# Performance work log

Hardware: AMD Instinct MI355X
Metric: run time of the kernel (lower is better)

## Reference

```python
"""Hybrid bidirectional encoder trunk, DEPTH consecutive layers.

Each layer: sandwich RMSNorm -> ONE combined input projection whose columns are
partitioned among four parallel head groups (A: differential attention, B: multi-head
latent attention, C: GQA with qk-RMSNorm and 2-D axial rotary, D: LongNet dilated
sliding-window attention) -> head-group outputs concatenated -> ONE output projection
-> post RMSNorm -> residual add; then sandwich-normed dense SwiGLU FFN. A T5 relative
position bias table (32 buckets, one column per head of A and D) is shared by all layers.
All mixers are bidirectional.

Inputs: x (BATCH, SEQ, D_MODEL) float32; per-layer weights stacked on a leading DEPTH axis.
Output: (BATCH, SEQ, D_MODEL).
"""
import math
import jax
import jax.numpy as jnp
from jax import lax
import numpy as np

D_MODEL = 2048
BATCH = 1
SEQ = 16384
DEPTH = 4

HEAD_DIM = 128
HEADS_PER_MIXER = D_MODEL // HEAD_DIM // 4
D_MIX = 4 * HEADS_PER_MIXER * HEAD_DIM
Q_BLOCK = 128
GRID_W = 64
NORM_EPS = 1e-6
ROPE_THETA = 10000.0

A_HEADS = HEADS_PER_MIXER
A_HALF = HEAD_DIM // 2
B_HEADS = HEADS_PER_MIXER
B_Q_RANK = 512
B_KV_RANK = 256
B_NOPE = 128
B_ROPE = 64
B_V = HEAD_DIM
C_HEADS = HEADS_PER_MIXER
C_KV_HEADS = C_HEADS // 2
D_HEADS = HEADS_PER_MIXER
D_PATTERNS = ((128, 1), (512, 4), (2048, 16))
D_PAD = max(w // 2 for w, _ in D_PATTERNS)

REL_BUCKETS = 32
REL_MAX_DIST = 1024
REL_HEADS = A_HEADS + D_HEADS

FFN_HIDDEN = -(-(8 * D_MODEL) // (3 * 256)) * 256

A_W = A_HEADS * HEAD_DIM
C_QW = C_HEADS * HEAD_DIM
C_KVW = C_KV_HEADS * HEAD_DIM
D_W = D_HEADS * HEAD_DIM
IN_SIZES = (A_W, A_W, A_W, B_Q_RANK, B_KV_RANK, B_ROPE, C_QW, C_KVW, C_KVW, D_W, D_W, D_W)
IN_COLS = sum(IN_SIZES)
SPLIT_POINTS = tuple(sum(IN_SIZES[:i + 1]) for i in range(len(IN_SIZES) - 1))


def _rmsnorm(x, g):
    xf = x.astype(jnp.float32)
    y = xf * lax.rsqrt(jnp.mean(xf * xf, axis=-1, keepdims=True) + NORM_EPS)
    return (y * g.astype(jnp.float32)).astype(x.dtype)


def _rope_cos_sin(pos, dim):
    inv = ROPE_THETA ** (-jnp.arange(0, dim, 2, dtype=jnp.float32) / dim)
    ang = pos.astype(jnp.float32)[:, None] * inv[None, :]
    return jnp.cos(ang), jnp.sin(ang)


def _apply_rope(x, cos, sin):
    half = x.shape[-1] // 2
    x1 = x[..., :half].astype(jnp.float32)
    x2 = x[..., half:].astype(jnp.float32)
    c = cos[None, :, None, :]
    s = sin[None, :, None, :]
    return jnp.concatenate([x1 * c - x2 * s, x2 * c + x1 * s], axis=-1).astype(x.dtype)


def _axial_rope(x, cos_r, sin_r, cos_c, sin_c):
    half = x.shape[-1] // 2
    return jnp.concatenate([_apply_rope(x[..., :half], cos_r, sin_r),
                            _apply_rope(x[..., half:], cos_c, sin_c)], axis=-1)


def _t5_bucket(rel):
    half = REL_BUCKETS // 2
    max_exact = half // 2
    ret = jnp.where(rel > 0, half, 0)
    n = jnp.abs(rel)
    nf = jnp.maximum(n, max_exact).astype(jnp.float32)
    large = max_exact + (jnp.log(nf / max_exact) / math.log(REL_MAX_DIST / max_exact)
                         * (half - max_exact)).astype(jnp.int32)
    large = jnp.minimum(large, half - 1)
    return ret + jnp.where(n < max_exact, n, large)


def _blocked_attention(q, k, v):
    b, s, hq, dq = q.shape
    hk = k.shape[2]
    g = hq // hk
    nb = s // Q_BLOCK
    scale = dq ** -0.5
    qblocks = jnp.swapaxes(q.reshape(b, nb, Q_BLOCK, hk, g, dq), 0, 1)

    def block(qb):
        logits = jnp.einsum('bqhgd,bkhd->bhgqk', qb, k).astype(jnp.float32) * scale
        p = jax.nn.softmax(logits, axis=-1)
        return jnp.einsum('bhgqk,bkhd->bqhgd', p.astype(v.dtype), v)

    o = lax.map(block, qblocks)
    return jnp.swapaxes(o, 0, 1).reshape(b, s, hq, v.shape[-1])


def _diff_attention(q, k, v, lam, bias_table):
    b, s = q.shape[0], q.shape[1]
    nb = s // Q_BLOCK
    scale = A_HALF ** -0.5
    kpos = jnp.arange(s, dtype=jnp.int32)
    qblocks = jnp.swapaxes(q.reshape(b, nb, Q_BLOCK, A_HEADS, 2, A_HALF), 0, 1)
    starts = jnp.arange(nb, dtype=jnp.int32) * Q_BLOCK

    def block(args):
        qb, start = args
        qpos = start + jnp.arange(Q_BLOCK, dtype=jnp.int32)
        bias = bias_table[_t5_bucket(kpos[None, :] - qpos[:, None])].astype(jnp.float32)
        logits = jnp.einsum('bqhmd,bkhmd->bmhqk', qb, k).astype(jnp.float32) * scale
        logits = logits + jnp.transpose(bias, (2, 0, 1))[None, None]
        p = jax.nn.softmax(logits, axis=-1)
        w = p[:, 0] - lam * p[:, 1]
        return jnp.einsum('bhqk,bkhd->bqhd', w.astype(v.dtype), v)

    o = lax.map(block, (qblocks, starts))
    return jnp.swapaxes(o, 0, 1).reshape(b, s, A_HEADS, HEAD_DIM)


def _dilated_offsets():
    rows = []
    for w, r in D_PATTERNS:
        n = (w // 2) // r
        rows.append(np.arange(-n, n + 1, dtype=np.int32) * r)
    return jnp.asarray(np.stack(rows))


def _dilated_attention(q, k, v, bias_table):
    b, s, h, d = q.shape
    nb = s // Q_BLOCK
    scale = d ** -0.5
    offs = _dilated_offsets()
    bias = jnp.transpose(bias_table[_t5_bucket(offs)], (0, 2, 1)).astype(jnp.float32)
    pad = ((0, 0), (D_PAD, D_PAD), (0, 0), (0, 0))
    kp = jnp.pad(k, pad)
    vp = jnp.pad(v, pad)
    qblocks = jnp.swapaxes(q.reshape(b, nb, Q_BLOCK, h, d), 0, 1)
    starts = jnp.arange(nb, dtype=jnp.int32) * Q_BLOCK

    def block(args):
        qb, start = args
        qpos = start + jnp.arange(Q_BLOCK, dtype=jnp.int32)
        kpos = qpos[:, None, None] + offs[None]
        valid = (kpos >= 0) & (kpos < s)
        kg = kp[:, kpos + D_PAD]
        vg = vp[:, kpos + D_PAD]
        logits = jnp.einsum('bqhd,bqpjhd->bqphj', qb, kg).astype(jnp.float32) * scale + bias[None, None]
        logits = jnp.where(valid[None, :, :, None, :], logits, -jnp.inf)
        lse = jax.nn.logsumexp(logits, axis=-1)
        p = jnp.exp(logits - lse[..., None])
        o = jnp.einsum('bqphj,bqpjhd->bqphd', p.astype(v.dtype), vg)
        alpha = jax.nn.softmax(lse, axis=2)
        return jnp.einsum('bqph,bqphd->bqhd', alpha.astype(v.dtype), o)

    o = lax.map(block, (qblocks, starts))
    return jnp.swapaxes(o, 0, 1).reshape(b, s, h, d)


def setup_inputs(seed: int = 0) -> dict:
    key = jax.random.key(seed)
    ks = jax.random.split(key, 18)
    f32 = jnp.float32

    def nrm(k, shape, scale):
        return jax.random.normal(k, shape, f32) * scale

    def gain(k, shape):
        return 1.0 + 0.02 * jax.random.normal(k, shape, f32)

    return {
        'x': nrm(ks[0], (BATCH, SEQ, D_MODEL), 1.0),
        'rel_bias': nrm(ks[1], (REL_BUCKETS, REL_HEADS), 0.5),
        'norm_mix_pre': gain(ks[2], (DEPTH, D_MODEL)),
        'norm_mix_post': gain(ks[3], (DEPTH, D_MODEL)),
        'norm_ffn_pre': gain(ks[4], (DEPTH, D_MODEL)),
        'norm_ffn_post': gain(ks[5], (DEPTH, D_MODEL)),
        'w_in': nrm(ks[6], (DEPTH, D_MODEL, IN_COLS), D_MODEL ** -0.5),
        'diff_lambda': nrm(ks[7], (DEPTH, 4, A_HALF), 0.1),
        'diff_subln': gain(ks[8], (DEPTH, HEAD_DIM)),
        'mla_q_norm': gain(ks[9], (DEPTH, B_Q_RANK)),
        'mla_kv_norm': gain(ks[10], (DEPTH, B_KV_RANK)),
        'mla_w_uq': nrm(ks[11], (DEPTH, B_Q_RANK, B_HEADS * (B_NOPE + B_ROPE)), B_Q_RANK ** -0.5),
        'mla_w_ukv': nrm(ks[12], (DEPTH, B_KV_RANK, B_HEADS * (B_NOPE + B_V)), B_KV_RANK ** -0.5),
        'gqa_q_norm': gain(ks[13], (DEPTH, HEAD_DIM)),
        'gqa_k_norm': gain(ks[14], (DEPTH, HEAD_DIM)),
        'w_out': nrm(ks[15], (DEPTH, D_MIX, D_MODEL), D_MIX ** -0.5),
        'w_gate_up': nrm(ks[16], (DEPTH, D_MODEL, 2 * FFN_HIDDEN), D_MODEL ** -0.5),
        'w_down': nrm(ks[17], (DEPTH, FFN_HIDDEN, D_MODEL), FFN_HIDDEN ** -0.5),
    }


def reference(x, rel_bias, norm_mix_pre, norm_mix_post, norm_ffn_pre, norm_ffn_post, w_in,
              diff_lambda, diff_subln, mla_q_norm, mla_kv_norm, mla_w_uq, mla_w_ukv,
              gqa_q_norm, gqa_k_norm, w_out, w_gate_up, w_down):
    b, s, _ = x.shape
    rows = s // GRID_W
    pos = jnp.arange(s, dtype=jnp.int32)
    row_idx = jnp.repeat(jnp.arange(rows, dtype=jnp.int32), GRID_W)
    col_idx = pos % GRID_W
    cos_1d, sin_1d = _rope_cos_sin(pos, B_ROPE)
    cos_r, sin_r = _rope_cos_sin(row_idx, HEAD_DIM // 2)
    cos_c, sin_c = _rope_cos_sin(col_idx, HEAD_DIM // 2)
    bias_a = rel_bias[:, :A_HEADS]
    bias_d = rel_bias[:, A_HEADS:]

    for l in range(DEPTH):
        h = _rmsnorm(x, norm_mix_pre[l])
        (a_q, a_k, a_v, b_cq, b_ckv, b_kpe, c_q, c_k, c_v, d_q, d_k, d_v) = jnp.split(
            h @ w_in[l], SPLIT_POINTS, axis=-1)

        lam_init = 0.8 - 0.6 * math.exp(-0.3 * l)
        lv = diff_lambda[l].astype(jnp.float32)
        lam = jnp.exp(jnp.sum(lv[0] * lv[1])) - jnp.exp(jnp.sum(lv[2] * lv[3])) + lam_init
        o_a = _diff_attention(a_q.reshape(b, s, A_HEADS, 2, A_HALF),
                              a_k.reshape(b, s, A_HEADS, 2, A_HALF),
                              a_v.reshape(b, s, A_HEADS, HEAD_DIM), lam, bias_a)
        o_a = _rmsnorm(o_a, diff_subln[l]) * (1.0 - lam_init)

        q_b = (_rmsnorm(b_cq, mla_q_norm[l]) @ mla_w_uq[l]).reshape(b, s, B_HEADS, B_NOPE + B_ROPE)
        kv_b = (_rmsnorm(b_ckv, mla_kv_norm[l]) @ mla_w_ukv[l]).reshape(b, s, B_HEADS, B_NOPE + B_V)
        q_b = jnp.concatenate([q_b[..., :B_NOPE], _apply_rope(q_b[..., B_NOPE:], cos_1d, sin_1d)], axis=-1)
        k_pe = jnp.broadcast_to(_apply_rope(b_kpe[:, :, None, :], cos_1d, sin_1d), (b, s, B_HEADS, B_ROPE))
        k_b = jnp.concatenate([kv_b[..., :B_NOPE], k_pe], axis=-1)
        o_b = _blocked_attention(q_b, k_b, kv_b[..., B_NOPE:])

        q_c = _axial_rope(_rmsnorm(c_q.reshape(b, s, C_HEADS, HEAD_DIM), gqa_q_norm[l]), cos_r, sin_r, cos_c, sin_c)
        k_c = _axial_rope(_rmsnorm(c_k.reshape(b, s, C_KV_HEADS, HEAD_DIM), gqa_k_norm[l]), cos_r, sin_r, cos_c, sin_c)
        o_c = _blocked_attention(q_c, k_c, c_v.reshape(b, s, C_KV_HEADS, HEAD_DIM))

        o_d = _dilated_attention(d_q.reshape(b, s, D_HEADS, HEAD_DIM),
                                 d_k.reshape(b, s, D_HEADS, HEAD_DIM),
                                 d_v.reshape(b, s, D_HEADS, HEAD_DIM), bias_d)

        mix = jnp.concatenate([o_a, o_b, o_c, o_d], axis=2).reshape(b, s, D_MIX)
        x = x + _rmsnorm(mix @ w_out[l], norm_mix_post[l])

        h = _rmsnorm(x, norm_ffn_pre[l])
        gate, up = jnp.split(h @ w_gate_up[l], 2, axis=-1)
        x = x + _rmsnorm((jax.nn.silu(gate) * up) @ w_down[l], norm_ffn_post[l])
    return x
```

## Files before the change

### kernel.hip

```cpp
#include <hip/hip_runtime.h>
#include <hip/hip_cooperative_groups.h>
#include <cstdio>
#include <cstdint>
namespace cg = cooperative_groups;

#ifndef MK_MULTI
#define MK_MULTI 0
#endif
#ifndef MK_PHMASK
#define MK_PHMASK 0xFFFFF
#endif
#define PHON(k) constexpr (((MK_PHMASK) >> (k)) & 1)

typedef unsigned short bf16_t;
typedef short bf16x8 __attribute__((ext_vector_type(8)));
typedef short s16x4 __attribute__((ext_vector_type(4)));
typedef float f32x2 __attribute__((ext_vector_type(2)));
typedef float f32x4 __attribute__((ext_vector_type(4)));
typedef float f32x16 __attribute__((ext_vector_type(16)));
typedef unsigned u32x2 __attribute__((ext_vector_type(2)));
typedef unsigned u32x4 __attribute__((ext_vector_type(4)));
#define LAS __attribute__((address_space(3)))

constexpr int S = 16384, DM = 2048, DEPTH = 4, NPROJ = 4928, LDP = 5120, FF = 5632, NGU = 2 * FF;
constexpr float EPS = 1e-6f;
constexpr int C_AQ = 0, C_AK = 512, C_AV = 1024, C_BCQ = 1536, C_BCKV = 2048, C_BKPE = 2304, C_CQ = 2368, C_CK = 2880, C_CV = 3136, C_DQ = 3392, C_DK = 3904, C_DV = 4416;
constexpr int TOFF = 1408, TBLN = 2824;

constexpr size_t MiB = 1u << 20;
constexpr size_t WS_PAR = 0, WS_TBLA = 1 * MiB, WS_TBLD = 1 * MiB + 65536, WS_COS = 2 * MiB, WS_SIN = 4 * MiB;
constexpr size_t WS_W = 8 * MiB, LW = 96 * MiB;
constexpr size_t W_IN = 0, W_UQ = 20 * MiB, W_UKV = 21 * MiB, W_OUT = 22 * MiB, W_GU = 30 * MiB, W_D = 74 * MiB;
constexpr size_t WS_H = 392 * MiB, WS_PROJ = 456 * MiB, WS_CQN = 616 * MiB, WS_CKVN = 632 * MiB, WS_KPE = 640 * MiB, WS_QC = 642 * MiB, WS_KC = 658 * MiB;
constexpr size_t WS_QB = 666 * MiB, WS_KVB = 690 * MiB, WS_MIX = 722 * MiB, WS_Y = 786 * MiB, WS_HID = 914 * MiB, WS_TMP = 1090 * MiB, WS_END = 1122 * MiB;

constexpr int LDS_BYTES = 147456;

__device__ __forceinline__ float bf2f(unsigned short b) { return __uint_as_float(((unsigned)b) << 16); }
__device__ __forceinline__ unsigned f2bf(float f) { unsigned u = __float_as_uint(f); return (u + 0x7fffu + ((u >> 16) & 1u)) >> 16; }
__device__ __forceinline__ unsigned pk2(float lo, float hi) { return f2bf(lo) | (f2bf(hi) << 16); }
__device__ __forceinline__ unsigned cvt_pk_bf16(float lo, float hi) { unsigned r; asm volatile("v_cvt_pk_bf16_f32 %0, %1, %2" : "=v"(r) : "v"(lo), "v"(hi)); return r; }
__device__ __forceinline__ float wave_sum(float v) {
#pragma unroll
    for (int o = 1; o < 64; o <<= 1) v += __shfl_xor(v, o);
    return v;
}

namespace pg8 {
constexpr int BM = 256, BK = 64, HALF = 128, HTB = HALF * BK * 2, STAGE_BYTES = 8 * HTB, NXCD = 8, WGM = 8;
__host__ __device__ __forceinline__ int lds_byte(int r, int c) { const int st = (r >> 4) * 2 + (c >> 5), rr = r & 15, cc = c & 31, ob = rr * 64 + cc * 2; return st * 1024 + (ob ^ (((ob >> 9) & 1) << 5)); }
__host__ __device__ __forceinline__ void stage_rc(int b, int& R, int& C) { const int st = b / 1024, sb = b % 1024, swz = sb ^ (((sb >> 9) & 1) << 5); R = (st >> 1) * 16 + swz / 64; C = (st & 1) * 32 + (swz % 64) / 2; }
__host__ __device__ __forceinline__ int perm32(int rho) { const int n = rho >> 4, i = rho & 15; return 8 * (i >> 2) + 4 * n + (i & 3); }

struct Unit { int pm, pn; };
struct Gemm { const bf16_t* A; const bf16_t* Bt; int M, N, K; };

struct StaticOrder {
    int nM, nN, nwg, G, c;
    __host__ __device__ void init(int M, int N, int G_, int c_) { nM = M / BM; nN = N / BM; nwg = nM * nN; G = G_; c = c_; }
    __host__ __device__ bool next(int i, Unit& u) const {
        const long L = (long)i * G + c; if (L >= nwg) return false;
        int wgid = (int)L; { const int q = nwg / NXCD, r = nwg % NXCD, xcd = wgid % NXCD, off = wgid / NXCD; wgid = (xcd < r ? xcd * (q + 1) : r * (q + 1) + (xcd - r) * q) + off; }
        const int nig = WGM * nN, gid = wgid / nig, fm = gid * WGM, gsz = (nM - fm) < WGM ? (nM - fm) : WGM;
        u.pm = fm + ((wgid % nig) % gsz); u.pn = (wgid % nig) / gsz; return true;
    }
    __device__ __forceinline__ void a_ready(const Unit&) const {}
    __device__ __forceinline__ void done(const Unit&) const {}
};

struct EpiBf16 {
    static constexpr bool PERM = true, AFTER_DRAIN = false;
    bf16_t* O; int ldc;
    __device__ __forceinline__ void operator()(const f32x4 (&acc)[2][2][4][2], const Unit& u, int wr, int wc, int fr, int fq) const {
        const int row0 = u.pm * BM + wr * 64 + fr; const int col0 = u.pn * BM + wc * 32 + 8 * fq;
#pragma unroll
        for (int ai = 0; ai < 2; ++ai)
#pragma unroll
            for (int m = 0; m < 4; ++m) { bf16_t* rowp = O + (size_t)(row0 + ai * HALF + m * 16) * ldc + col0;
#pragma unroll
                for (int bj = 0; bj < 2; ++bj) { const f32x4 v0 = acc[ai][bj][m][0], v1 = acc[ai][bj][m][1];
                    u32x4 w; w.x = cvt_pk_bf16(v0[0], v0[1]); w.y = cvt_pk_bf16(v0[2], v0[3]); w.z = cvt_pk_bf16(v1[0], v1[1]); w.w = cvt_pk_bf16(v1[2], v1[3]);
                    *(u32x4*)(rowp + bj * HALF) = w; } }
    }
};
struct EpiF32 {
    static constexpr bool PERM = false, AFTER_DRAIN = false;
    float* O; int ldc;
    __device__ __forceinline__ void operator()(const f32x4 (&acc)[2][2][4][2], const Unit& u, int wr, int wc, int fr, int fq) const {
        const int row0 = u.pm * BM + wr * 64 + fr; const int col0 = u.pn * BM + wc * 32 + 4 * fq;
#pragma unroll
        for (int ai = 0; ai < 2; ++ai)
#pragma unroll
            for (int m = 0; m < 4; ++m) { float* rowp = O + (size_t)(row0 + ai * HALF + m * 16) * ldc + col0;
#pragma unroll
                for (int bj = 0; bj < 2; ++bj)
#pragma unroll
                    for (int n = 0; n < 2; ++n) *(f32x4*)(rowp + bj * HALF + n * 16) = acc[ai][bj][m][n]; }
    }
};
__device__ __forceinline__ float silu_mul(float g, float u) {
    const float e = __builtin_amdgcn_exp2f(-g * 1.4426950408889634f);
    return g * __builtin_amdgcn_rcpf(1.0f + e) * u;
}
struct EpiSwiGLU {
    static constexpr bool PERM = true, AFTER_DRAIN = false;
    bf16_t* O; int ldc;
    __device__ __forceinline__ void operator()(const f32x4 (&acc)[2][2][4][2], const Unit& u, int wr, int wc, int fr, int fq) const {
        const int row0 = u.pm * BM + wr * 64 + fr; const int col0 = u.pn * HALF + wc * 32 + 8 * fq;
#pragma unroll
        for (int ai = 0; ai < 2; ++ai)
#pragma unroll
            for (int m = 0; m < 4; ++m) { bf16_t* rowp = O + (size_t)(row0 + ai * HALF + m * 16) * ldc + col0;
                const f32x4 g0 = acc[ai][0][m][0], g1 = acc[ai][0][m][1], u0 = acc[ai][1][m][0], u1 = acc[ai][1][m][1];
                u32x4 w; w.x = cvt_pk_bf16(silu_mul(g0[0], u0[0]), silu_mul(g0[1], u0[1])); w.y = cvt_pk_bf16(silu_mul(g0[2], u0[2]), silu_mul(g0[3], u0[3]));
                w.z = cvt_pk_bf16(silu_mul(g1[0], u1[0]), silu_mul(g1[1], u1[1])); w.w = cvt_pk_bf16(silu_mul(g1[2], u1[2]), silu_mul(g1[3], u1[3]));
                *(u32x4*)rowp = w; }
    }
};

template <class Epi, class Sched, bool ALIGN_EPI = false, bool SP2 = false>
__device__ __forceinline__ void gemm_phase(LAS unsigned char* lds, const Gemm g, const Sched& S, const Epi& E) {
    int tid_ = threadIdx.x; asm volatile("" : "+v"(tid_));
    const int tid = tid_, wid = __builtin_amdgcn_readfirstlane(tid >> 6), lane = tid & 63, wr = wid >> 2, wc = wid & 3, fr = lane & 15, fq = lane >> 4;
    int K_ = g.K; asm volatile("" : "+s"(K_));
    const int K = K_, nt = K / BK;
    unsigned voffA[2], voffB[2];
#pragma unroll
    for (int i = 0; i < 2; ++i) { int R, C; stage_rc(tid * 16 + i * 8192, R, C); const int Rb = Epi::PERM ? ((R & ~31) + perm32(R & 31)) : R;
        voffA[i] = (unsigned)(R * K + C) * 2u; voffB[i] = (unsigned)(Rb * K + C) * 2u; }
    const size_t kstep = (size_t)(BK * 2);
    const size_t hstep = (size_t)HALF * K * 2;
    const size_t tstep = 2 * hstep;
    const unsigned ldsw = (unsigned)wid * 1024u;
    const int aoff = lds_byte(wr * 64 + fr, fq * 8), boff = lds_byte(wc * 32 + fr, fq * 8);
#define PG8_SA(b, h) (((b) * 2 + (h)) * HTB)
#define PG8_SB(b, h) ((4 + (b) * 2 + (h)) * HTB)
#define PG8_STAGE(bufoff, gbase, voff) do { _Pragma("unroll") for (int _i = 0; _i < 2; ++_i) \
        __builtin_amdgcn_global_load_lds((const unsigned*)((const char*)(gbase) + (voff)[_i]), (LAS unsigned*)(lds + (bufoff) + ldsw + _i * 8192), 16, 0, 0); } while (0)
#define PG8_LDA(dst, b, h) do { _Pragma("unroll") for (int m = 0; m < 4; ++m) _Pragma("unroll") for (int k = 0; k < 2; ++k) dst[m][k] = *(const LAS bf16x8*)(lds + PG8_SA(b, h) + aoff + m * 2048 + k * 1024); } while (0)
#define PG8_LDB(dst, b, h) do { _Pragma("unroll") for (int n = 0; n < 2; ++n) _Pragma("unroll") for (int k = 0; k < 2; ++k) dst[n][k] = *(const LAS bf16x8*)(lds + PG8_SB(b, h) + boff + n * 2048 + k * 1024); } while (0)
#define PG8_MMA(ai, bj, At, Bt) do { __builtin_amdgcn_s_setprio(1); _Pragma("unroll") for (int m = 0; m < 4; ++m) _Pragma("unroll") for (int n = 0; n < 2; ++n) _Pragma("unroll") for (int k = 0; k < 2; ++k) \
        acc[ai][bj][m][n] = __builtin_amdgcn_mfma_f32_16x16x32_bf16(Bt[n][k], At[m][k], acc[ai][bj][m][n], 0, 0, 0); __builtin_amdgcn_s_setprio(0); } while (0)
#define PG8_WAIT_V(n) asm volatile("s_waitcnt vmcnt(" #n ")" ::: "memory")
#define PG8_WAIT_L(n) asm volatile("s_waitcnt lgkmcnt(" #n ")" ::: "memory")
#define PG8_BAR __builtin_amdgcn_s_barrier()
#define PG8_SCHED __builtin_amdgcn_sched_barrier(0)
    Unit cur, nxt; int ui = 0;
    if (!S.next(0, cur)) return;
    f32x4 acc[2][2][4][2];
#pragma unroll
    for (int a = 0; a < 2; ++a)
#pragma unroll
        for (int b = 0; b < 2; ++b)
#pragma unroll
            for (int m = 0; m < 4; ++m)
#pragma unroll
                for (int n = 0; n < 2; ++n) acc[a][b][m][n] = (f32x4){0.f, 0.f, 0.f, 0.f};
    bf16x8 At[4][2], B0[2][2], B1[2][2];
    const char* cA = (const char*)g.A + (size_t)cur.pm * tstep; const char* cB = (const char*)g.Bt + (size_t)cur.pn * tstep;
    S.a_ready(cur);
    if constexpr (SP2) {
        PG8_STAGE(PG8_SB(0, 0), cB, voffB); PG8_STAGE(PG8_SB(0, 1), cB + hstep, voffB); PG8_STAGE(PG8_SA(0, 0), cA, voffA); PG8_STAGE(PG8_SA(0, 1), cA + hstep, voffA);
        if (wr == 1) PG8_BAR;
        PG8_WAIT_V(2); PG8_BAR;
        PG8_STAGE(PG8_SB(1, 0), cB + kstep, voffB); PG8_STAGE(PG8_SA(1, 0), cA + kstep, voffA); PG8_STAGE(PG8_SB(1, 1), cB + hstep + kstep, voffB);
        PG8_WAIT_V(6); PG8_BAR;
    } else {
        PG8_STAGE(PG8_SB(0, 0), cB, voffB); PG8_STAGE(PG8_SA(0, 0), cA, voffA); PG8_STAGE(PG8_SB(0, 1), cB + hstep, voffB); PG8_STAGE(PG8_SA(0, 1), cA + hstep, voffA);
        if (wr == 1) PG8_BAR;
        PG8_WAIT_V(4); PG8_BAR;
        PG8_STAGE(PG8_SB(1, 0), cB + kstep, voffB); PG8_STAGE(PG8_SA(1, 0), cA + kstep, voffA); PG8_STAGE(PG8_SB(1, 1), cB + hstep + kstep, voffB);
        PG8_WAIT_V(6); PG8_BAR;
    }
    for (;;) {
        const bool has_next = S.next(ui + 1, nxt);
        const char* nA = has_next ? (const char*)g.A + (size_t)nxt.pm * tstep : cA; const char* nB = has_next ? (const char*)g.Bt + (size_t)nxt.pn * tstep : cB;
        for (int t = 0; t < nt; t += 2) {
            const bool last = (t == nt - 2);
            const char* a1 = cA + (size_t)(t + 1) * kstep;
            const char* a2 = last ? nA : cA + (size_t)(t + 2) * kstep; const char* b2 = last ? nB : cB + (size_t)(t + 2) * kstep;
            const char* a3 = a2 + kstep; const char* b3 = b2 + kstep;
            if (last && has_next) S.a_ready(nxt);
            if constexpr (SP2) {
            PG8_LDB(B0, 0, 0); PG8_LDB(B1, 0, 1); PG8_SCHED; PG8_LDA(At, 0, 0); PG8_STAGE(PG8_SA(1, 1), a1 + hstep, voffA);
            PG8_WAIT_V(8); PG8_WAIT_L(0); PG8_BAR; PG8_MMA(0, 0, At, B0); PG8_MMA(0, 1, At, B1); PG8_BAR; PG8_SCHED;
            PG8_LDA(At, 0, 1); PG8_STAGE(PG8_SB(0, 0), b2, voffB); PG8_STAGE(PG8_SB(0, 1), b2 + hstep, voffB); PG8_STAGE(PG8_SA(0, 0), a2, voffA);
            PG8_WAIT_V(8); PG8_WAIT_L(0); PG8_BAR; PG8_MMA(1, 0, At, B0); PG8_MMA(1, 1, At, B1); PG8_BAR; PG8_SCHED;
            PG8_LDB(B0, 1, 0); PG8_LDB(B1, 1, 1); PG8_SCHED; PG8_LDA(At, 1, 0); PG8_STAGE(PG8_SA(0, 1), a2 + hstep, voffA);
            PG8_WAIT_V(8); PG8_WAIT_L(0); PG8_BAR; PG8_MMA(0, 0, At, B0); PG8_MMA(0, 1, At, B1); PG8_BAR; PG8_SCHED;
            PG8_LDA(At, 1, 1); PG8_STAGE(PG8_SB(1, 0), b3, voffB); PG8_STAGE(PG8_SB(1, 1), b3 + hstep, voffB); PG8_STAGE(PG8_SA(1, 0), a3, voffA);
            PG8_WAIT_V(8); PG8_WAIT_L(0); PG8_BAR; PG8_MMA(1, 0, At, B0); PG8_MMA(1, 1, At, B1); PG8_BAR; PG8_SCHED;
            } else {
            PG8_LDB(B0, 0, 0); PG8_SCHED; PG8_LDA(At, 0, 0); PG8_STAGE(PG8_SA(1, 1), a1 + hstep, voffA);
            PG8_WAIT_L(8); PG8_BAR; PG8_WAIT_L(0); PG8_MMA(0, 0, At, B0); PG8_BAR; PG8_SCHED;
            PG8_LDB(B1, 0, 1); PG8_STAGE(PG8_SB(0, 0), b2, voffB);
            PG8_BAR; PG8_WAIT_L(0); PG8_MMA(0, 1, At, B1); PG8_BAR;
            PG8_LDA(At, 0, 1); PG8_STAGE(PG8_SA(0, 0), a2, voffA);
            PG8_BAR; PG8_WAIT_L(0); PG8_MMA(1, 0, At, B0); PG8_BAR; PG8_SCHED;
            PG8_STAGE(PG8_SB(0, 1), b2 + hstep, voffB);
            PG8_WAIT_V(6); PG8_BAR; PG8_MMA(1, 1, At, B1); PG8_BAR;
            PG8_LDB(B0, 1, 0); PG8_SCHED; PG8_LDA(At, 1, 0); PG8_STAGE(PG8_SA(0, 1), a2 + hstep, voffA);
            PG8_WAIT_L(8); PG8_BAR; PG8_WAIT_L(0); PG8_MMA(0, 0, At, B0); PG8_BAR; PG8_SCHED;
            PG8_LDB(B1, 1, 1); PG8_STAGE(PG8_SB(1, 0), b3, voffB);
            PG8_BAR; PG8_WAIT_L(0); PG8_MMA(0, 1, At, B1); PG8_BAR;
            PG8_LDA(At, 1, 1); PG8_STAGE(PG8_SA(1, 0), a3, voffA);
            PG8_BAR; PG8_WAIT_L(0); PG8_MMA(1, 0, At, B0); PG8_BAR; PG8_SCHED;
            PG8_STAGE(PG8_SB(1, 1), b3 + hstep, voffB);
            PG8_WAIT_V(6); PG8_BAR; PG8_MMA(1, 1, At, B1); PG8_BAR;
            }
        }
        if constexpr (ALIGN_EPI) { if (wr == 0) PG8_BAR; }
        if constexpr (!Epi::AFTER_DRAIN) { E(acc, cur, wr, wc, fr, fq); S.done(cur); }
        if (!has_next) break;
#pragma unroll
        for (int a = 0; a < 2; ++a)
#pragma unroll
            for (int b = 0; b < 2; ++b)
#pragma unroll
                for (int m = 0; m < 4; ++m)
#pragma unroll
                    for (int n = 0; n < 2; ++n) acc[a][b][m][n] = (f32x4){0.f, 0.f, 0.f, 0.f};
        cur = nxt; cA = nA; cB = nB; ++ui;
        if constexpr (ALIGN_EPI) { if (wr == 1) PG8_BAR; }
    }
    PG8_WAIT_V(0);
    if constexpr (!ALIGN_EPI) { if (wr == 0) PG8_BAR; }
    PG8_BAR;
#undef PG8_SA
#undef PG8_SB
#undef PG8_STAGE
#undef PG8_LDA
#undef PG8_LDB
#undef PG8_MMA
#undef PG8_WAIT_V
#undef PG8_WAIT_L
#undef PG8_BAR
#undef PG8_SCHED
}
}

namespace att {
constexpr int NW = 8, QBLK = 32, KVBLK = 64;
constexpr int SHM_V = KVBLK * 128 * 2;
#define SBAR() __builtin_amdgcn_sched_barrier(0)
__device__ __forceinline__ int crow(int r, int hi) { return (r & 3) + 8 * (r >> 2) + 4 * hi; }
__device__ __forceinline__ unsigned cvtpk(float lo, float hi) { unsigned r; asm volatile("v_cvt_pk_bf16_f32 %0, %1, %2" : "=v"(r) : "v"(lo), "v"(hi)); return r; }

__device__ __forceinline__ void partialSM(f32x16& p0, f32x16& p1, float& m_reg, float& mn, float& alpha, const float C, const float thr_raw, const float cb) {
  float pmax = p0[0];
#pragma unroll
  for (int r = 1; r < 16; ++r) pmax = fmaxf(pmax, p0[r]);
#pragma unroll
  for (int r = 0; r < 16; ++r) pmax = fmaxf(pmax, p1[r]);
  { auto rr = __builtin_amdgcn_permlane32_swap(__float_as_uint(pmax), __float_as_uint(pmax), false, false);
    pmax = fmaxf(__uint_as_float(rr[0]), __uint_as_float(rr[1])); }
  pmax += cb;
  if (__builtin_expect(__all(pmax - m_reg <= thr_raw), 1)) { mn = m_reg; alpha = 1.f; }
  else { mn = fmaxf(m_reg, pmax); alpha = __builtin_amdgcn_exp2f((m_reg - mn) * C); m_reg = mn; }
  const float mnC = (cb - mn) * C;
#pragma unroll
  for (int r = 0; r < 16; ++r) p0[r] = fmaf(p0[r], C, mnC);
#pragma unroll
  for (int r = 0; r < 16; ++r) p1[r] = fmaf(p1[r], C, mnC);
#pragma unroll
  for (int r = 0; r < 16; ++r) p0[r] = __builtin_amdgcn_exp2f(p0[r]);
}
__device__ __forceinline__ void finishSM(f32x16& p0, f32x16& p1, float alpha, float& l_reg, bf16x8& pa0, bf16x8& pa1, bf16x8& pa2, bf16x8& pa3) {
#pragma unroll
  for (int r = 0; r < 16; ++r) p1[r] = __builtin_amdgcn_exp2f(p1[r]);
  float ps = 0;
#pragma unroll
  for (int r = 0; r < 16; ++r) ps += p0[r];
#pragma unroll
  for (int r = 0; r < 16; ++r) ps += p1[r];
  { auto rr = __builtin_amdgcn_permlane32_swap(__float_as_uint(ps), __float_as_uint(ps), false, false);
    ps = __uint_as_float(rr[0]) + __uint_as_float(rr[1]); }
  l_reg = l_reg * alpha + ps;
#define PK4(P, BASE, OUT) do { unsigned a0 = cvtpk(P[BASE + 0], P[BASE + 1]), a1 = cvtpk(P[BASE + 2], P[BASE + 3]);   \
    unsigned b0 = cvtpk(P[BASE + 4], P[BASE + 5]), b1 = cvtpk(P[BASE + 6], P[BASE + 7]);                              \
    auto r0 = __builtin_amdgcn_permlane32_swap(a0, b0, false, false); auto r1 = __builtin_amdgcn_permlane32_swap(a1, b1, false, false); \
    u32x4 w = {r0[0], r1[0], r0[1], r1[1]}; OUT = *reinterpret_cast<bf16x8*>(&w); } while (0)
  PK4(p0, 0, pa0); PK4(p0, 8, pa1); PK4(p1, 0, pa2); PK4(p1, 8, pa3);
#undef PK4
}
template <int NDQ, int NQL>
__device__ __forceinline__ void qkt(f32x16& p0, f32x16& p1, const char* Ks, const bf16x8* qr, const char* qls, int r32, int hi) {
  constexpr int ROWB = NDQ * 32, NQR = NDQ - NQL;
  p0 = f32x16{}; p1 = f32x16{};
#pragma unroll
  for (int d0 = 0; d0 < NDQ; ++d0) { const int cb = (d0 * 16 + hi * 8) * 2;
    bf16x8 b0 = *reinterpret_cast<const bf16x8*>(Ks + r32 * ROWB + (cb ^ ((r32 & 7) << 4)));
    bf16x8 b1 = *reinterpret_cast<const bf16x8*>(Ks + (32 + r32) * ROWB + (cb ^ ((r32 & 7) << 4)));
    bf16x8 q;
    if constexpr (NQL > 0) { if (d0 < NQR) q = qr[d0 < NQR ? d0 : 0]; else q = *reinterpret_cast<const bf16x8*>(qls + (d0 - NQR) * 1024); }
    else q = qr[d0];
    p0 = __builtin_amdgcn_mfma_f32_32x32x16_bf16(b0, q, p0, 0, 0, 0);
    p1 = __builtin_amdgcn_mfma_f32_32x32x16_bf16(b1, q, p1, 0, 0, 0); }
}
__device__ __forceinline__ int v_st(int k, int c) { const int kk = (k & ~0xC) | ((k & 4) << 1) | ((k & 8) >> 1); return ((kk >> 3) * 4 + (c >> 5)) * 512 + ((kk & 7) * 32 + (c & 31)) * 2; }
__device__ __forceinline__ int v_rd_base(int lane) { return ((lane & 3) << 3) | (((lane >> 2) & 3) << 6) | (((lane >> 4) & 1) << 5) | (((lane >> 5) & 1) << 8); }
constexpr int v_rd_off(int d0, int ks, int half) { return d0 * 512 + ks * 4096 + half * 2048; }
template <int OFF> __device__ __forceinline__ s16x4 tr_read(int vb) {
  s16x4 r; asm volatile("ds_read_b64_tr_b16 %0, %1 offset:%2" : "=&v"(r) : "v"(vb), "i"(OFF) : "memory"); return r;
}
template <int D0> __device__ __forceinline__ void pv_one(f32x16& od, int vb, bf16x8 pa0, bf16x8 pa1, bf16x8 pa2, bf16x8 pa3) {
  const s16x4 l0 = tr_read<v_rd_off(D0, 0, 0)>(vb), h0 = tr_read<v_rd_off(D0, 0, 1)>(vb), l1 = tr_read<v_rd_off(D0, 1, 0)>(vb), h1 = tr_read<v_rd_off(D0, 1, 1)>(vb);
  const s16x4 l2 = tr_read<v_rd_off(D0, 2, 0)>(vb), h2 = tr_read<v_rd_off(D0, 2, 1)>(vb), l3 = tr_read<v_rd_off(D0, 3, 0)>(vb), h3 = tr_read<v_rd_off(D0, 3, 1)>(vb);
  asm volatile("s_waitcnt lgkmcnt(0)" ::: "memory"); SBAR();
#define PK(L, H) (bf16x8){L[0], L[1], L[2], L[3], H[0], H[1], H[2], H[3]}
  od = __builtin_amdgcn_mfma_f32_32x32x16_bf16(pa0, PK(l0, h0), od, 0, 0, 0);
  od = __builtin_amdgcn_mfma_f32_32x32x16_bf16(pa1, PK(l1, h1), od, 0, 0, 0);
  od = __builtin_amdgcn_mfma_f32_32x32x16_bf16(pa2, PK(l2, h2), od, 0, 0, 0);
  od = __builtin_amdgcn_mfma_f32_32x32x16_bf16(pa3, PK(l3, h3), od, 0, 0, 0);
#undef PK
}
__device__ __forceinline__ void pv_d0(f32x16* o, int vb, bf16x8 pa0, bf16x8 pa1, bf16x8 pa2, bf16x8 pa3) {
  pv_one<0>(o[0], vb, pa0, pa1, pa2, pa3); pv_one<1>(o[1], vb, pa0, pa1, pa2, pa3); pv_one<2>(o[2], vb, pa0, pa1, pa2, pa3); pv_one<3>(o[3], vb, pa0, pa1, pa2, pa3);
}

constexpr int LDS_K_OFF = 2 * SHM_V, LDS_WS_OFF = LDS_K_OFF + 2 * 12 * 2048, LDS_TBL_OFF = LDS_WS_OFF + NW * 64 * 4, LDS_Q_OFF = LDS_TBL_OFF + ((TBLN * 4 + 15) / 16) * 16;
static_assert(LDS_Q_OFF + NW * 4096 <= 131072, "attention LDS map");

template <int NDQ, int BIAS, int EPI, int SDEPTH, int NQL = 0>
__device__ __forceinline__ void attn_unit(const bf16_t* __restrict__ Qb, int ldq, const bf16_t* __restrict__ Kh, int ldk, const bf16_t* __restrict__ K2, int ldk2,
                                          const bf16_t* __restrict__ Vh, int ldv, int kbeg, int nkeys, int q0, const float* __restrict__ tblg, float cb_lo, float cb_hi,
                                          float C, float thr_raw, bf16_t* __restrict__ Obf, int ldo, float* __restrict__ tmp, float lam, const float* __restrict__ subln, float post, char* lds) {
  constexpr int ROWB = NDQ * 32, SHM_K = 64 * ROWB;
  int tid_ = threadIdx.x; asm volatile("" : "+v"(tid_));
  const int tid = tid_, wid = tid >> 6, lane = tid & 63, r32 = lane & 31, hi = lane >> 5;
  char* V_lds = lds; char* K_lds = lds + LDS_K_OFF;
  float* ws = (float*)(lds + LDS_WS_OFF) + wid * 64; float* li_l = ws; float* al_l = ws + 32;
  float* tbl_l = (float*)(lds + LDS_TBL_OFF);
  __syncthreads();
  if constexpr (BIAS) { for (int i = tid; i < TBLN; i += 512) tbl_l[i] = tblg[i]; }
  float m_reg = -1e30f, l_reg = 0; f32x16 o[4] = {}; bf16x8 qr[NDQ - NQL];
  const bf16_t* Qw = Qb + (long)(wid * QBLK + r32) * ldq + hi * 8;
  char* qls = lds + LDS_Q_OFF + wid * 4096 + lane * 16;
#pragma unroll
  for (int d0 = 0; d0 < NDQ - NQL; ++d0) qr[d0] = *reinterpret_cast<const bf16x8*>(Qw + d0 * 16);
#pragma unroll
  for (int d0 = NDQ - NQL; d0 < NDQ; ++d0) *reinterpret_cast<bf16x8*>(qls + (d0 - (NDQ - NQL)) * 1024) = *reinterpret_cast<const bf16x8*>(Qw + d0 * 16);
  const int sr = tid >> 4, sc = (tid & 15) * 8, vst0 = v_st(sr, sc), vst1 = v_st(32 + sr, sc);
  const int sr8 = tid >> 3, sc8 = (tid & 7) * 8;
  const int vb0 = (int)(uintptr_t)V_lds + v_rd_base(lane);
  const int qlane = q0 + wid * QBLK + r32;
  struct { bf16x8 vs0, vs1, ks0, ks1, ks2; } sr_[SDEPTH];
#define KSWZ(row, colB) ((row) * ROWB + ((colB) ^ (((row) & 7) << 4)))
#define SLOAD(i, k0) do { sr_[i].vs0 = *reinterpret_cast<const bf16x8*>(&Vh[(long)((k0) + sr) * ldv + sc]); sr_[i].vs1 = *reinterpret_cast<const bf16x8*>(&Vh[(long)((k0) + 32 + sr) * ldv + sc]); \
    if constexpr (NDQ == 4) { sr_[i].ks0 = *reinterpret_cast<const bf16x8*>(&Kh[(long)((k0) + sr8) * ldk + sc8]); } \
    else { sr_[i].ks0 = *reinterpret_cast<const bf16x8*>(&Kh[(long)((k0) + sr) * ldk + sc]); sr_[i].ks1 = *reinterpret_cast<const bf16x8*>(&Kh[(long)((k0) + 32 + sr) * ldk + sc]); \
      if constexpr (NDQ == 12) { sr_[i].ks2 = *reinterpret_cast<const bf16x8*>(&K2[(long)((k0) + sr8) * ldk2 + sc8]); } } } while (0)
#define SWRITE(b, i) do { *(bf16x8*)(V_lds + (b) * SHM_V + vst0) = sr_[i].vs0; *(bf16x8*)(V_lds + (b) * SHM_V + vst1) = sr_[i].vs1; \
    if constexpr (NDQ == 4) { *(bf16x8*)(K_lds + (b) * SHM_K + KSWZ(sr8, sc8 * 2)) = sr_[i].ks0; } \
    else { *(bf16x8*)(K_lds + (b) * SHM_K + KSWZ(sr, sc * 2)) = sr_[i].ks0; *(bf16x8*)(K_lds + (b) * SHM_K + KSWZ(32 + sr, sc * 2)) = sr_[i].ks1; \
      if constexpr (NDQ == 12) { *(bf16x8*)(K_lds + (b) * SHM_K + KSWZ(sr8, 256 + sc8 * 2)) = sr_[i].ks2; } } } while (0)
#define SWAIT() do { if constexpr (SDEPTH == 2) { if constexpr (NDQ == 4) asm volatile("s_waitcnt vmcnt(3)" ::: "memory"); else if constexpr (NDQ == 8) asm volatile("s_waitcnt vmcnt(4)" ::: "memory"); else asm volatile("s_waitcnt vmcnt(5)" ::: "memory"); } \
    else asm volatile("s_waitcnt vmcnt(0)" ::: "memory"); } while (0)
#define RESC(a) do { if (__any((a) < 1.f)) { if (hi == 0) al_l[r32] = (a); asm volatile("s_waitcnt lgkmcnt(0)" ::: "memory"); \
    _Pragma("unroll") for (int d = 0; d < 4; ++d) _Pragma("unroll") for (int r = 0; r < 16; ++r) o[d][r] *= al_l[crow(r, hi)]; } } while (0)
#define BIASADD(P0, P1, kt0, CB) do { CB = 0.f; if constexpr (BIAS) { const int dlo_ = (kt0) - q0 - 255, dhi_ = (kt0) + 63 - q0; \
    if (dlo_ >= 1024) CB = cb_hi; else if (dhi_ <= -1024) CB = cb_lo; \
    else { const float* tb_ = tbl_l + ((kt0) - qlane + TOFF + 4 * hi); \
      _Pragma("unroll") for (int r = 0; r < 16; ++r) { P0[r] += tb_[(r & 3) + 8 * (r >> 2)]; P1[r] += tb_[32 + (r & 3) + 8 * (r >> 2)]; } } } } while (0)
  f32x16 pA0, pA1, pB0, pB1; float mnA, mnB, alA, alB, cbA, cbB; bf16x8 pa0, pa1, pa2, pa3; const int NT = nkeys / KVBLK;
  constexpr int SE = 0, SO = SDEPTH - 1;
  SLOAD(SE, kbeg); asm volatile("s_waitcnt vmcnt(0)" ::: "memory"); SWRITE(0, SE); __syncthreads();
  qkt<NDQ, NQL>(pA0, pA1, K_lds, qr, qls, r32, hi); BIASADD(pA0, pA1, kbeg, cbA); partialSM(pA0, pA1, m_reg, mnA, alA, C, thr_raw, cbA);
  SLOAD(SO, kbeg + KVBLK); if constexpr (SDEPTH == 2) { if (2 < NT) SLOAD(SE, kbeg + 2 * KVBLK); }
  SWAIT(); SWRITE(1, SO); __syncthreads();
  for (int j = 1; j + 1 < NT; j += 2) {
    SBAR(); qkt<NDQ, NQL>(pB0, pB1, K_lds + SHM_K, qr, qls, r32, hi);
    finishSM(pA0, pA1, alA, l_reg, pa0, pa1, pa2, pa3); SBAR();
    SLOAD(SO, kbeg + (j + SDEPTH) * KVBLK); SBAR();
    pv_d0(o, vb0, pa0, pa1, pa2, pa3); BIASADD(pB0, pB1, kbeg + j * KVBLK, cbB); partialSM(pB0, pB1, m_reg, mnB, alB, C, thr_raw, cbB);
    __syncthreads(); SWAIT(); SWRITE(0, SE);
    RESC(alB); __syncthreads();
    SBAR(); qkt<NDQ, NQL>(pA0, pA1, K_lds, qr, qls, r32, hi);
    finishSM(pB0, pB1, alB, l_reg, pa0, pa1, pa2, pa3); SBAR();
    if (SDEPTH == 1 || j + 3 < NT) SLOAD(SE, kbeg + (j + 1 + SDEPTH) * KVBLK); SBAR();
    pv_d0(o, vb0 + (int)SHM_V, pa0, pa1, pa2, pa3); BIASADD(pA0, pA1, kbeg + (j + 1) * KVBLK, cbA); partialSM(pA0, pA1, m_reg, mnA, alA, C, thr_raw, cbA);
    __syncthreads(); SWAIT(); SWRITE(1, SO);
    RESC(alA); __syncthreads();
  }
  SBAR(); qkt<NDQ, NQL>(pB0, pB1, K_lds + SHM_K, qr, qls, r32, hi);
  finishSM(pA0, pA1, alA, l_reg, pa0, pa1, pa2, pa3); SBAR();
  pv_d0(o, vb0, pa0, pa1, pa2, pa3); BIASADD(pB0, pB1, kbeg + (NT - 1) * KVBLK, cbB); partialSM(pB0, pB1, m_reg, mnB, alB, C, thr_raw, cbB);
  __syncthreads(); RESC(alB);
  finishSM(pB0, pB1, alB, l_reg, pa0, pa1, pa2, pa3); SBAR();
  pv_d0(o, vb0 + (int)SHM_V, pa0, pa1, pa2, pa3);
  if (hi == 0) li_l[r32] = l_reg; asm volatile("s_waitcnt lgkmcnt(0)" ::: "memory");
  float rli[16];
#pragma unroll
  for (int r = 0; r < 16; ++r) rli[r] = __builtin_amdgcn_rcpf(li_l[crow(r, hi)]);
  if constexpr (EPI == 0) {
    bf16_t* Ow = Obf + (long)(wid * QBLK) * ldo;
#pragma unroll
    for (int r = 0; r < 16; ++r) { const int orow = crow(r, hi);
#pragma unroll
      for (int d0 = 0; d0 < 4; ++d0) Ow[(long)orow * ldo + d0 * 32 + r32] = (bf16_t)f2bf(o[d0][r] * rli[r]); }
  } else if constexpr (EPI == 1) {
    float* Tw = tmp + (wid * QBLK) * 128;
#pragma unroll
    for (int r = 0; r < 16; ++r) { const int orow = crow(r, hi);
#pragma unroll
      for (int d0 = 0; d0 < 4; ++d0) Tw[orow * 128 + d0 * 32 + r32] = o[d0][r] * rli[r]; }
  } else {
    const float* Tw = tmp + (wid * QBLK) * 128; bf16_t* Ow = Obf + (long)(wid * QBLK) * ldo;
    float sg[4];
#pragma unroll
    for (int d0 = 0; d0 < 4; ++d0) sg[d0] = subln[d0 * 32 + r32] * post;
#pragma unroll
    for (int r = 0; r < 16; ++r) { const int orow = crow(r, hi); float v[4]; float ss = 0.f;
#pragma unroll
      for (int d0 = 0; d0 < 4; ++d0) { v[d0] = Tw[orow * 128 + d0 * 32 + r32] - lam * (o[d0][r] * rli[r]); ss += v[d0] * v[d0]; }
      ss += __shfl_xor(ss, 1); ss += __shfl_xor(ss, 2); ss += __shfl_xor(ss, 4); ss += __shfl_xor(ss, 8); ss += __shfl_xor(ss, 16);
      const float rs = rsqrtf(ss * (1.0f / 128.0f) + EPS);
#pragma unroll
      for (int d0 = 0; d0 < 4; ++d0) Ow[(long)orow * ldo + d0 * 32 + r32] = (bf16_t)f2bf(v[d0] * rs * sg[d0]); }
  }
#undef KSWZ
#undef SLOAD
#undef SWRITE
#undef SWAIT
#undef RESC
#undef BIASADD
}
}

__device__ __forceinline__ void transpose_item(const float* __restrict__ W, int K, int N, bf16_t* __restrict__ WT, int k0, int n0, int drow0, LAS float* scr, int lane) {
#pragma unroll 8
    for (int i = 0; i < 32; ++i) { const int kk = 2 * i + (lane >> 5); scr[kk * 33 + (lane & 31)] = W[(size_t)(k0 + kk) * N + n0 + (lane & 31)]; }
    asm volatile("s_waitcnt lgkmcnt(0)" ::: "memory");
    const int c = lane & 7;
#pragma unroll
    for (int j = 0; j < 4; ++j) { const int n = (lane >> 3) + 8 * j; const LAS float* s = scr + (8 * c) * 33 + n;
        u32x4 o; o.x = pk2(s[0 * 33], s[1 * 33]); o.y = pk2(s[2 * 33], s[3 * 33]); o.z = pk2(s[4 * 33], s[5 * 33]); o.w = pk2(s[6 * 33], s[7 * 33]);
        *(u32x4*)(WT + (size_t)(drow0 + n) * K + k0 + 8 * c) = o; }
    asm volatile("s_waitcnt lgkmcnt(0)" ::: "memory");
}
template <int MODE>
__device__ __forceinline__ void transpose_matrix(const float* __restrict__ W, int K, int N, bf16_t* __restrict__ WT, LAS float* scr, int lane, int gw, int NGW) {
    const int nblk = N / 32, nitems = (K / 64) * nblk;
    for (int it = gw; it < nitems; it += NGW) { const int kb = it / nblk, nb = it % nblk, n0 = 32 * nb; int drow0 = n0;
        if (MODE == 1) { const int c = n0 < FF ? n0 : n0 - FF; drow0 = 256 * (c / 128) + (c % 128) + (n0 < FF ? 0 : 128); }
        transpose_item(W, K, N, WT, 64 * kb, n0, drow0, scr, lane); }
}
__device__ __forceinline__ int t5_bucket(int d) {
    const int ret = d > 0 ? 16 : 0; const int n = d < 0 ? -d : d;
    if (n < 8) return ret + n;
    const float v = logf((float)n / 8.0f) / 4.852030263919617f * 8.0f;
    int large = 8 + (int)v; if (large > 15) large = 15;
    return ret + large;
}
__device__ __forceinline__ void norm_row(const float* __restrict__ xrow, const float* __restrict__ g, bf16_t* __restrict__ hrow, int lane) {
    f32x4 v[8]; float ss = 0.f;
#pragma unroll
    for (int j = 0; j < 8; ++j) { v[j] = ((const f32x4*)xrow)[lane + 64 * j]; ss += (v[j].x * v[j].x + v[j].y * v[j].y) + (v[j].z * v[j].z + v[j].w * v[j].w); }
    const float rs = rsqrtf(wave_sum(ss) * (1.0f / DM) + EPS);
#pragma unroll
    for (int j = 0; j < 8; ++j) { const f32x4 gg = ((const f32x4*)g)[lane + 64 * j];
        u32x2 w; w.x = pk2(v[j].x * rs * gg.x, v[j].y * rs * gg.y); w.y = pk2(v[j].z * rs * gg.z, v[j].w * rs * gg.w); ((u32x2*)hrow)[lane + 64 * j] = w; }
}
__device__ __forceinline__ void norm_add_row(const float* __restrict__ yrow, const float* __restrict__ xirow, float* __restrict__ xorow, const float* __restrict__ gpost,
                                             const float* __restrict__ gpre, bf16_t* __restrict__ hrow, int lane) {
    f32x4 v[8]; float ss = 0.f;
#pragma unroll
    for (int j = 0; j < 8; ++j) { v[j] = ((const f32x4*)yrow)[lane + 64 * j]; ss += (v[j].x * v[j].x + v[j].y * v[j].y) + (v[j].z * v[j].z + v[j].w * v[j].w); }
    const float rs = rsqrtf(wave_sum(ss) * (1.0f / DM) + EPS);
    float ss2 = 0.f;
#pragma unroll
    for (int j = 0; j < 8; ++j) { const f32x4 gg = ((const f32x4*)gpost)[lane + 64 * j]; const f32x4 xx = ((const f32x4*)xirow)[lane + 64 * j];
        v[j] = xx + v[j] * rs * gg; ((f32x4*)xorow)[lane + 64 * j] = v[j];
        ss2 += (v[j].x * v[j].x + v[j].y * v[j].y) + (v[j].z * v[j].z + v[j].w * v[j].w); }
    if (gpre) {
        const float rs2 = rsqrtf(wave_sum(ss2) * (1.0f / DM) + EPS);
#pragma unroll
        for (int j = 0; j < 8; ++j) { const f32x4 gg = ((const f32x4*)gpre)[lane + 64 * j];
            u32x2 w; w.x = pk2(v[j].x * rs2 * gg.x, v[j].y * rs2 * gg.y); w.y = pk2(v[j].z * rs2 * gg.z, v[j].w * rs2 * gg.w); ((u32x2*)hrow)[lane + 64 * j] = w; }
    }
}

__device__ __forceinline__ void head_norm_axial(const bf16_t* __restrict__ src, bf16_t* __restrict__ dst, const float* __restrict__ g, const float* __restrict__ COS, const float* __restrict__ SIN, int row, int t) {
    float v[8];
#pragma unroll
    for (int s = 0; s < 4; ++s) { const unsigned w = *(const unsigned*)(src + 32 * s + 2 * t); v[2 * s] = bf2f((unsigned short)(w & 0xffff)); v[2 * s + 1] = bf2f((unsigned short)(w >> 16)); }
    float ss = 0.f;
#pragma unroll
    for (int i = 0; i < 8; ++i) ss += v[i] * v[i];
    ss += __shfl_xor(ss, 1); ss += __shfl_xor(ss, 2); ss += __shfl_xor(ss, 4); ss += __shfl_xor(ss, 8);
    const float rs = rsqrtf(ss * (1.0f / 128.0f) + EPS);
#pragma unroll
    for (int s = 0; s < 4; ++s) { v[2 * s] *= rs * g[32 * s + 2 * t]; v[2 * s + 1] *= rs * g[32 * s + 2 * t + 1]; }
    const int pr = row >> 6, pc = row & 63;
    float o[8];
#pragma unroll
    for (int e = 0; e < 2; ++e) { const int i = 2 * t + e;
        { const float c = COS[pr * 32 + i], s = SIN[pr * 32 + i]; const float x1 = v[e], x2 = v[2 + e]; o[e] = x1 * c - x2 * s; o[2 + e] = x2 * c + x1 * s; }
        { const float c = COS[pc * 32 + i], s = SIN[pc * 32 + i]; const float x1 = v[4 + e], x2 = v[6 + e]; o[4 + e] = x1 * c - x2 * s; o[6 + e] = x2 * c + x1 * s; } }
#pragma unroll
    for (int s = 0; s < 4; ++s) *(unsigned*)(dst + 32 * s + 2 * t) = pk2(o[2 * s], o[2 * s + 1]);
}

struct Args { const float* in[18]; float* out; unsigned char* ws; int ph_lo, ph_hi; };

__global__ void __launch_bounds__(512, 2) mega_fwd(Args args) {
    extern __shared__ __attribute__((aligned(16))) unsigned char lds[];
    const int G = gridDim.x, bid = blockIdx.x, NGW = G * 8;
    typedef const __attribute__((address_space(4))) Args* KArgP;
    LAS unsigned char* ldsl = (LAS unsigned char*)lds;
#define x_in (kap->in[0])
#define rel_bias (kap->in[1])
#define norm_mix_pre (kap->in[2])
#define norm_mix_post (kap->in[3])
#define norm_ffn_pre (kap->in[4])
#define norm_ffn_post (kap->in[5])
#define w_in (kap->in[6])
#define diff_lambda (kap->in[7])
#define diff_subln (kap->in[8])
#define mla_q_norm (kap->in[9])
#define mla_kv_norm (kap->in[10])
#define mla_w_uq (kap->in[11])
#define mla_w_ukv (kap->in[12])
#define gqa_q_norm (kap->in[13])
#define gqa_k_norm (kap->in[14])
#define w_out (kap->in[15])
#define w_gate_up (kap->in[16])
#define w_down (kap->in[17])
#define xres (kap->out)
#define ws (kap->ws)
#define PAR ((float*)(ws + WS_PAR))
#define TBLA ((float*)(ws + WS_TBLA))
#define TBLD ((float*)(ws + WS_TBLD))
#define COS ((float*)(ws + WS_COS))
#define SIN ((float*)(ws + WS_SIN))
#define H ((bf16_t*)(ws + WS_H))
#define PROJ ((bf16_t*)(ws + WS_PROJ))
#define CQN ((bf16_t*)(ws + WS_CQN))
#define CKVN ((bf16_t*)(ws + WS_CKVN))
#define KPE ((bf16_t*)(ws + WS_KPE))
#define QC ((bf16_t*)(ws + WS_QC))
#define KC ((bf16_t*)(ws + WS_KC))
#define QB ((bf16_t*)(ws + WS_QB))
#define KVB ((bf16_t*)(ws + WS_KVB))
#define MIX ((bf16_t*)(ws + WS_MIX))
#define Y ((float*)(ws + WS_Y))
#define HID ((bf16_t*)(ws + WS_HID))
#define TMP ((float*)(ws + WS_TMP))
#define wl (ws + WS_W + (size_t)l * LW)

    const int lo = args.ph_lo, hi_ph = args.ph_hi; int ph = 0;
#define PH_BEGIN if (ph >= lo && ph < hi_ph) { KArgP kap = (KArgP)__builtin_amdgcn_kernarg_segment_ptr(); asm volatile("" : "+s"(kap)); \
    int tid_ = threadIdx.x; asm volatile("" : "+v"(tid_)); const int tid = tid_, lane = tid & 63, wave = __builtin_amdgcn_readfirstlane(tid >> 6), gw = bid * 8 + wave; (void)lane; (void)gw;
#define PH_END } if (ph >= lo && ph + 1 < hi_ph) { cg::this_grid().sync(); } ++ph;

    PH_BEGIN
    if PHON(0) {
        LAS float* scr = (LAS float*)(ldsl + wave * 16384);
        for (int l = 0; l < DEPTH; ++l) {
            transpose_matrix<0>(w_in + (size_t)l * DM * NPROJ, DM, NPROJ, (bf16_t*)(wl + W_IN), scr, lane, gw, NGW);
            transpose_matrix<0>(mla_w_uq + (size_t)l * 512 * 768, 512, 768, (bf16_t*)(wl + W_UQ), scr, lane, gw, NGW);
            transpose_matrix<0>(mla_w_ukv + (size_t)l * 256 * 1024, 256, 1024, (bf16_t*)(wl + W_UKV), scr, lane, gw, NGW);
            transpose_matrix<0>(w_out + (size_t)l * DM * DM, DM, DM, (bf16_t*)(wl + W_OUT), scr, lane, gw, NGW);
            transpose_matrix<1>(w_gate_up + (size_t)l * DM * NGU, DM, NGU, (bf16_t*)(wl + W_GU), scr, lane, gw, NGW);
            transpose_matrix<0>(w_down + (size_t)l * FF * DM, FF, DM, (bf16_t*)(wl + W_D), scr, lane, gw, NGW);
            { u32x4* z = (u32x4*)((bf16_t*)(wl + W_IN) + (size_t)NPROJ * DM); const int n16 = (LDP - NPROJ) * DM * 2 / 16;
              for (int i = bid * 512 + tid; i < n16; i += G * 512) z[i] = (u32x4){0u, 0u, 0u, 0u}; }
        }
        const int gt = bid * 512 + tid, NT_ = G * 512;
        for (int i = gt; i < 4 * TBLN; i += NT_) { const int h = i / TBLN, d = (i % TBLN) - TOFF; const int b = t5_bucket(d);
            TBLA[i] = rel_bias[b * 8 + h] * 8.0f;
            const int n = d < 0 ? -d : d; int mult = (n <= 64 ? 1 : 0) + (((n & 3) == 0 && n <= 256) ? 1 : 0) + (((n & 15) == 0 && n <= 1024) ? 1 : 0);
            TBLD[i] = mult ? (rel_bias[b * 8 + 4 + h] + logf((float)mult)) * 11.313708498984761f : -1e30f; }
        for (int i = gt; i < S * 32; i += NT_) { const int pos = i >> 5, f = i & 31;
            const float inv = (float)pow(10000.0, -(double)(2 * f) / 64.0); const float ang = (float)pos * inv;
            COS[i] = (float)cos((double)ang); SIN[i] = (float)sin((double)ang); }
        if (bid == 0 && tid < DEPTH) { const float* lv = diff_lambda + tid * 256; float s1 = 0.f, s2 = 0.f;
            for (int i = 0; i < 64; ++i) { s1 += lv[i] * lv[64 + i]; s2 += lv[128 + i] * lv[192 + i]; }
            const float lam_init = 0.8f - 0.6f * expf(-0.3f * (float)tid);
            PAR[tid] = expf(s1) - expf(s2) + lam_init; PAR[4 + tid] = lam_init; }
        for (int row = gw; row < S; row += NGW) norm_row(x_in + (size_t)row * DM, norm_mix_pre, H + (size_t)row * DM, lane);
    }
    PH_END

    for (int l = 0; l < DEPTH; ++l) {
        PH_BEGIN
        if PHON(1) { pg8::Gemm g{H, (const bf16_t*)(wl + W_IN), S, LDP, DM}; pg8::StaticOrder So; So.init(S, LDP, G, bid);
          pg8::EpiBf16 E{PROJ, LDP};
          pg8::gemm_phase<pg8::EpiBf16, pg8::StaticOrder, true, true>(ldsl, g, So, E); }
        PH_END
        PH_BEGIN
        if PHON(2) for (int row = gw; row < S; row += NGW) {
            const bf16_t* pr = PROJ + (size_t)row * LDP;
            { const u32x4 raw = *(const u32x4*)(pr + C_BCQ + lane * 8); float v[8];
              v[0] = __uint_as_float(raw.x << 16); v[1] = __uint_as_float(raw.x & 0xffff0000u); v[2] = __uint_as_float(raw.y << 16); v[3] = __uint_as_float(raw.y & 0xffff0000u);
              v[4] = __uint_as_float(raw.z << 16); v[5] = __uint_as_float(raw.z & 0xffff0000u); v[6] = __uint_as_float(raw.w << 16); v[7] = __uint_as_float(raw.w & 0xffff0000u);
              float ss = 0.f;
#pragma unroll
              for (int i = 0; i < 8; ++i) ss += v[i] * v[i];
              const float rs = rsqrtf(wave_sum(ss) * (1.0f / 512.0f) + EPS);
              const f32x4 g0 = *(const f32x4*)(mla_q_norm + l * 512 + lane * 8), g1 = *(const f32x4*)(mla_q_norm + l * 512 + lane * 8 + 4);
              u32x4 w; w.x = pk2(v[0] * rs * g0.x, v[1] * rs * g0.y); w.y = pk2(v[2] * rs * g0.z, v[3] * rs * g0.w); w.z = pk2(v[4] * rs * g1.x, v[5] * rs * g1.y); w.w = pk2(v[6] * rs * g1.z, v[7] * rs * g1.w);
              *(u32x4*)(CQN + (size_t)row * 512 + lane * 8) = w; }
            { const u32x2 raw = *(const u32x2*)(pr + C_BCKV + lane * 4); float v[4];
              v[0] = __uint_as_float(raw.x << 16); v[1] = __uint_as_float(raw.x & 0xffff0000u); v[2] = __uint_as_float(raw.y << 16); v[3] = __uint_as_float(raw.y & 0xffff0000u);
              float ss = v[0] * v[0] + v[1] * v[1] + v[2] * v[2] + v[3] * v[3];
              const float rs = rsqrtf(wave_sum(ss) * (1.0f / 256.0f) + EPS);
              const f32x4 g0 = *(const f32x4*)(mla_kv_norm + l * 256 + lane * 4);
              u32x2 w; w.x = pk2(v[0] * rs * g0.x, v[1] * rs * g0.y); w.y = pk2(v[2] * rs * g0.z, v[3] * rs * g0.w);
              *(u32x2*)(CKVN + (size_t)row * 256 + lane * 4) = w; }
            if (lane < 32) { const float x1 = bf2f(pr[C_BKPE + lane]), x2 = bf2f(pr[C_BKPE + 32 + lane]); const float c = COS[row * 32 + lane], s = SIN[row * 32 + lane];
              KPE[(size_t)row * 64 + lane] = (bf16_t)f2bf(x1 * c - x2 * s); KPE[(size_t)row * 64 + 32 + lane] = (bf16_t)f2bf(x2 * c + x1 * s); }
            { const int hd = lane >> 4, t = lane & 15;
              head_norm_axial(pr + C_CQ + hd * 128, QC + (size_t)row * 512 + hd * 128, gqa_q_norm + l * 128, COS, SIN, row, t);
              const int hk = hd & 1;
              if (lane < 32) head_norm_axial(pr + C_CK + hk * 128, KC + (size_t)row * 256 + hk * 128, gqa_k_norm + l * 128, COS, SIN, row, t); }
        }
        PH_END
        PH_BEGIN
        if PHON(3) { pg8::Gemm g{CQN, (const bf16_t*)(wl + W_UQ), S, 768, 512}; pg8::StaticOrder So; So.init(S, 768, G, bid);
          pg8::EpiBf16 E{QB, 768};
          pg8::gemm_phase<pg8::EpiBf16, pg8::StaticOrder, true, true>(ldsl, g, So, E); }
        if PHON(4) { pg8::Gemm g{CKVN, (const bf16_t*)(wl + W_UKV), S, 1024, 256}; pg8::StaticOrder So; So.init(S, 1024, G, bid);
          pg8::EpiBf16 E{KVB, 1024};
          pg8::gemm_phase<pg8::EpiBf16, pg8::StaticOrder, true, true>(ldsl, g, So, E); }
        PH_END
        PH_BEGIN
        if PHON(5) for (int row = gw; row < S; row += NGW) {
#pragma unroll
            for (int e = 0; e < 2; ++e) { const int p = lane + 64 * e, hd = p >> 5, i = p & 31; bf16_t* q = QB + (size_t)row * 768 + hd * 192 + 128 + i;
                const float x1 = bf2f(q[0]), x2 = bf2f(q[32]); const float c = COS[row * 32 + i], s = SIN[row * 32 + i];
                q[0] = (bf16_t)f2bf(x1 * c - x2 * s); q[32] = (bf16_t)f2bf(x2 * c + x1 * s); }
        }
        PH_END
        PH_BEGIN
        {
            const float lam = PAR[l], lam_init = PAR[4 + l];
            const float L2E = 1.4426950408889634f;
            if PHON(6) for (int u = bid; u < 256; u += G) { const int xq = u & 7, hd = xq & 3, qb = (u >> 3) + 32 * (xq >> 2), q0 = qb * 256;
                { const float sc = 0.125f; float* tmpu = TMP + (size_t)u * 256 * 128;
                  const float cb_lo = rel_bias[15 * 8 + hd] * 8.0f, cb_hi = rel_bias[31 * 8 + hd] * 8.0f;
                  att::attn_unit<4, 1, 1, 1>(PROJ + (size_t)q0 * LDP + C_AQ + hd * 128, LDP, PROJ + C_AK + hd * 128, LDP, nullptr, 0, PROJ + C_AV + hd * 128, LDP,
                                           0, S, q0, TBLA + hd * TBLN, cb_lo, cb_hi, sc * L2E, 8.0f / sc, nullptr, 0, tmpu, 0.f, nullptr, 0.f, (char*)lds);
                  att::attn_unit<4, 1, 2, 1>(PROJ + (size_t)q0 * LDP + C_AQ + hd * 128 + 64, LDP, PROJ + C_AK + hd * 128 + 64, LDP, nullptr, 0, PROJ + C_AV + hd * 128, LDP,
                                           0, S, q0, TBLA + hd * TBLN, cb_lo, cb_hi, sc * L2E, 8.0f / sc, MIX + (size_t)q0 * DM + hd * 128, DM, tmpu, lam, diff_subln + l * 128, 1.0f - lam_init, (char*)lds); }
            }
            if PHON(7) for (int u = bid; u < 256; u += G) { const int xq = u & 7, hd = xq & 3, qb = (u >> 3) + 32 * (xq >> 2), q0 = qb * 256;
                { const float sc = 0.07216878364870322f;
                  att::attn_unit<12, 0, 0, 1, 4>(QB + (size_t)q0 * 768 + hd * 192, 768, KVB + hd * 256, 1024, KPE, 64, KVB + hd * 256 + 128, 1024,
                                            0, S, q0, nullptr, 0.f, 0.f, sc * L2E, 8.0f / sc, MIX + (size_t)q0 * DM + 512 + hd * 128, DM, nullptr, 0.f, nullptr, 0.f, (char*)lds); }
            }
            if PHON(8) for (int u = bid; u < 256; u += G) { const int xq = u & 7, hd = xq & 3, qb = (u >> 3) + 32 * (xq >> 2), q0 = qb * 256;
                { const float sc = 0.08838834764831845f;
                  att::attn_unit<8, 0, 0, 1>(QC + (size_t)q0 * 512 + hd * 128, 512, KC + (hd >> 1) * 128, 256, nullptr, 0, PROJ + C_CV + (hd >> 1) * 128, LDP,
                                           0, S, q0, nullptr, 0.f, 0.f, sc * L2E, 8.0f / sc, MIX + (size_t)q0 * DM + 1024 + hd * 128, DM, nullptr, 0.f, nullptr, 0.f, (char*)lds); }
            }
            if PHON(9) for (int u = bid; u < 256; u += G) { const int xq = u & 7, hd = xq & 3, qb = (u >> 3) + 32 * (xq >> 2), q0 = qb * 256;
                { const float sc = 0.08838834764831845f;
                  const int kb = q0 - 1024 < 0 ? 0 : q0 - 1024, ke = q0 + 256 + 1024 > S ? S : q0 + 256 + 1024;
                  att::attn_unit<8, 1, 0, 1>(PROJ + (size_t)q0 * LDP + C_DQ + hd * 128, LDP, PROJ + C_DK + hd * 128, LDP, nullptr, 0, PROJ + C_DV + hd * 128, LDP,
                                           kb, ke - kb, q0, TBLD + hd * TBLN, 0.f, 0.f, sc * L2E, 8.0f / sc, MIX + (size_t)q0 * DM + 1536 + hd * 128, DM, nullptr, 0.f, nullptr, 0.f, (char*)lds); }
            }
            __syncthreads();
        }
        PH_END
        PH_BEGIN
        if PHON(10) { pg8::Gemm g{MIX, (const bf16_t*)(wl + W_OUT), S, DM, DM}; pg8::StaticOrder So; So.init(S, DM, G, bid);
          pg8::EpiF32 E{Y, DM};
          pg8::gemm_phase<pg8::EpiF32, pg8::StaticOrder, true, true>(ldsl, g, So, E); }
        PH_END
        PH_BEGIN
        if PHON(11) for (int row = gw; row < S; row += NGW)
            norm_add_row(Y + (size_t)row * DM, (l == 0 ? x_in : xres) + (size_t)row * DM, xres + (size_t)row * DM, norm_mix_post + l * DM, norm_ffn_pre + l * DM, H + (size_t)row * DM, lane);
        PH_END
        PH_BEGIN
        if PHON(12) { pg8::Gemm g{H, (const bf16_t*)(wl + W_GU), S, NGU, DM}; pg8::StaticOrder So; So.init(S, NGU, G, bid);
          pg8::EpiSwiGLU E{HID, FF};
          pg8::gemm_phase<pg8::EpiSwiGLU, pg8::StaticOrder, true, true>(ldsl, g, So, E); }
        PH_END
        PH_BEGIN
        if PHON(13) { pg8::Gemm g{HID, (const bf16_t*)(wl + W_D), S, DM, FF}; pg8::StaticOrder So; So.init(S, DM, G, bid);
          pg8::EpiF32 E{Y, DM};
          pg8::gemm_phase<pg8::EpiF32, pg8::StaticOrder, true, true>(ldsl, g, So, E); }
        PH_END
        PH_BEGIN
        if PHON(14) for (int row = gw; row < S; row += NGW)
            norm_add_row(Y + (size_t)row * DM, xres + (size_t)row * DM, xres + (size_t)row * DM, norm_ffn_post + l * DM, (l + 1 < DEPTH) ? norm_mix_pre + (l + 1) * DM : nullptr, H + (size_t)row * DM, lane);
        PH_END
    }
#undef PH_BEGIN
#undef PH_END
}
#undef x_in
#undef rel_bias
#undef norm_mix_pre
#undef norm_mix_post
#undef norm_ffn_pre
#undef norm_ffn_post
#undef w_in
#undef diff_lambda
#undef diff_subln
#undef mla_q_norm
#undef mla_kv_norm
#undef mla_w_uq
#undef mla_w_ukv
#undef gqa_q_norm
#undef gqa_k_norm
#undef w_out
#undef w_gate_up
#undef w_down
#undef xres
#undef ws
#undef PAR
#undef TBLA
#undef TBLD
#undef COS
#undef SIN
#undef H
#undef PROJ
#undef CQN
#undef CKVN
#undef KPE
#undef QC
#undef KC
#undef QB
#undef KVB
#undef MIX
#undef Y
#undef HID
#undef TMP
#undef wl

constexpr int N_PHASES = 1 + DEPTH * 10;

extern "C" void kernel_launch(void* const* d_in, const int* in_sizes, int n_in, void* d_out, int out_size, void* d_ws, size_t ws_size, hipStream_t stream) {
    static int grid = 0;
    if (grid == 0) {
        if (n_in != 18 || in_sizes[0] != S * DM || out_size != S * DM || ws_size < WS_END) {
            fprintf(stderr, "kernel_launch: unexpected shapes (n_in %d, in0 %d, out %d, ws %zu < %zu)\n", n_in, n_in > 0 ? in_sizes[0] : -1, out_size, ws_size, (size_t)WS_END); grid = -1; return; }
        int dev = 0, cus = 0, per_cu = 0;
        if (hipGetDevice(&dev) != hipSuccess || hipDeviceGetAttribute(&cus, hipDeviceAttributeMultiprocessorCount, dev) != hipSuccess) { grid = -1; return; }
        if (hipFuncSetAttribute((const void*)mega_fwd, hipFuncAttributeMaxDynamicSharedMemorySize, LDS_BYTES) != hipSuccess) { fprintf(stderr, "kernel_launch: hipFuncSetAttribute failed\n"); grid = -1; return; }
        if (hipOccupancyMaxActiveBlocksPerMultiprocessor(&per_cu, (const void*)mega_fwd, 512, LDS_BYTES) != hipSuccess || per_cu < 1) { fprintf(stderr, "kernel_launch: occupancy query says %d\n", per_cu); per_cu = 1; }
        (void)hipGetLastError();
        grid = cus;
    }
    if (grid < 0) return;
    Args a{};
    for (int i = 0; i < 18; ++i) a.in[i] = (const float*)d_in[i];
    a.out = (float*)d_out; a.ws = (unsigned char*)d_ws;
#if MK_MULTI
    for (int p = 0; p < N_PHASES; ++p) { a.ph_lo = p; a.ph_hi = p + 1; hipLaunchKernelGGL(mega_fwd, dim3(grid), dim3(512), LDS_BYTES, stream, a); }
#else
    a.ph_lo = 0; a.ph_hi = N_PHASES;
    void* kargs[] = {&a};
    hipError_t e = hipLaunchCooperativeKernel((const void*)mega_fwd, dim3(grid), dim3(512), kargs, LDS_BYTES, stream);
    if (e != hipSuccess) fprintf(stderr, "kernel_launch: cooperative launch failed: %s (grid %d)\n", hipGetErrorString(e), grid);
#endif
}
```

Baseline: 16.72 ms.

## Fold softmax scales into weights, seed QK accumulator with max, bf16 GEMM outputs

Several changes land together. The softmax scale and log2(e) are folded into the Q projection weights during weight transposition and head normalisation. The running max is pre-subtracted by seeding the first QK^T MFMA accumulator with -m, which removes per-element FMAs in the online softmax. The output and down projection GEMMs now write bf16 instead of fp32, and the norm-add phase handles two rows per wave. The LDS budget and MLA Q-in-LDS size grow, and new MK_DUP macros (default 1) wrap phases in repeat loops for experiments. These cut ALU work in attention and memory traffic in the residual path, at the cost of bf16 rounding of the projection outputs.

```diff
diff --git a/kernel.hip b/kernel.hip
--- a/kernel.hip
+++ b/kernel.hip
@@ -11,6 +11,12 @@
 #define MK_PHMASK 0xFFFFF
 #endif
 #define PHON(k) constexpr (((MK_PHMASK) >> (k)) & 1)
+#ifndef MK_DUP_GEMM
+#define MK_DUP_GEMM 1
+#endif
+#ifndef MK_DUP_ATT
+#define MK_DUP_ATT 1
+#endif
 
 typedef unsigned short bf16_t;
 typedef short bf16x8 __attribute__((ext_vector_type(8)));
@@ -34,7 +40,7 @@
 constexpr size_t WS_H = 392 * MiB, WS_PROJ = 456 * MiB, WS_CQN = 616 * MiB, WS_CKVN = 632 * MiB, WS_KPE = 640 * MiB, WS_QC = 642 * MiB, WS_KC = 658 * MiB;
 constexpr size_t WS_QB = 666 * MiB, WS_KVB = 690 * MiB, WS_MIX = 722 * MiB, WS_Y = 786 * MiB, WS_HID = 914 * MiB, WS_TMP = 1090 * MiB, WS_END = 1122 * MiB;
 
-constexpr int LDS_BYTES = 147456;
+constexpr int LDS_BYTES = 163840;
 
 __device__ __forceinline__ float bf2f(unsigned short b) { return __uint_as_float(((unsigned)b) << 16); }
 __device__ __forceinline__ unsigned f2bf(float f) { unsigned u = __float_as_uint(f); return (u + 0x7fffu + ((u >> 16) & 1u)) >> 16; }
@@ -246,7 +252,9 @@
 __device__ __forceinline__ int crow(int r, int hi) { return (r & 3) + 8 * (r >> 2) + 4 * hi; }
 __device__ __forceinline__ unsigned cvtpk(float lo, float hi) { unsigned r; asm volatile("v_cvt_pk_bf16_f32 %0, %1, %2" : "=v"(r) : "v"(lo), "v"(hi)); return r; }
 
-__device__ __forceinline__ void partialSM(f32x16& p0, f32x16& p1, float& m_reg, float& mn, float& alpha, const float C, const float thr_raw, const float cb) {
+constexpr float THR2 = 8.0f * 1.4426950408889634f;
+template <bool FIRST>
+__device__ __forceinline__ void partialSM(f32x16& p0, f32x16& p1, float& mC, float& alpha) {
   float pmax = p0[0];
 #pragma unroll
   for (int r = 1; r < 16; ++r) pmax = fmaxf(pmax, p0[r]);
@@ -254,14 +262,12 @@
   for (int r = 0; r < 16; ++r) pmax = fmaxf(pmax, p1[r]);
   { auto rr = __builtin_amdgcn_permlane32_swap(__float_as_uint(pmax), __float_as_uint(pmax), false, false);
     pmax = fmaxf(__uint_as_float(rr[0]), __uint_as_float(rr[1])); }
-  pmax += cb;
-  if (__builtin_expect(__all(pmax - m_reg <= thr_raw), 1)) { mn = m_reg; alpha = 1.f; }
-  else { mn = fmaxf(m_reg, pmax); alpha = __builtin_amdgcn_exp2f((m_reg - mn) * C); m_reg = mn; }
-  const float mnC = (cb - mn) * C;
-#pragma unroll
-  for (int r = 0; r < 16; ++r) p0[r] = fmaf(p0[r], C, mnC);
-#pragma unroll
-  for (int r = 0; r < 16; ++r) p1[r] = fmaf(p1[r], C, mnC);
+  if (!FIRST && __builtin_expect(__all(pmax <= THR2), 1)) { alpha = 1.f; }
+  else { const float delta = FIRST ? fmaxf(pmax, -200.f) : fmaxf(pmax, 0.f); alpha = FIRST ? 1.f : __builtin_amdgcn_exp2f(-delta); mC += delta;
+#pragma unroll
+    for (int r = 0; r < 16; ++r) p0[r] -= delta;
+#pragma unroll
+    for (int r = 0; r < 16; ++r) p1[r] -= delta; }
 #pragma unroll
   for (int r = 0; r < 16; ++r) p0[r] = __builtin_amdgcn_exp2f(p0[r]);
 }
@@ -284,9 +290,8 @@
 #undef PK4
 }
 template <int NDQ, int NQL>
-__device__ __forceinline__ void qkt(f32x16& p0, f32x16& p1, const char* Ks, const bf16x8* qr, const char* qls, int r32, int hi) {
+__device__ __forceinline__ void qkt(f32x16& p0, f32x16& p1, const f32x16& negm, const char* Ks, const bf16x8* qr, const char* qls, int r32, int hi) {
   constexpr int ROWB = NDQ * 32, NQR = NDQ - NQL;
-  p0 = f32x16{}; p1 = f32x16{};
 #pragma unroll
   for (int d0 = 0; d0 < NDQ; ++d0) { const int cb = (d0 * 16 + hi * 8) * 2;
     bf16x8 b0 = *reinterpret_cast<const bf16x8*>(Ks + r32 * ROWB + (cb ^ ((r32 & 7) << 4)));
@@ -294,8 +299,8 @@
     bf16x8 q;
     if constexpr (NQL > 0) { if (d0 < NQR) q = qr[d0 < NQR ? d0 : 0]; else q = *reinterpret_cast<const bf16x8*>(qls + (d0 - NQR) * 1024); }
     else q = qr[d0];
-    p0 = __builtin_amdgcn_mfma_f32_32x32x16_bf16(b0, q, p0, 0, 0, 0);
-    p1 = __builtin_amdgcn_mfma_f32_32x32x16_bf16(b1, q, p1, 0, 0, 0); }
+    if (d0 == 0) { p0 = __builtin_amdgcn_mfma_f32_32x32x16_bf16(b0, q, negm, 0, 0, 0); p1 = __builtin_amdgcn_mfma_f32_32x32x16_bf16(b1, q, negm, 0, 0, 0); }
+    else { p0 = __builtin_amdgcn_mfma_f32_32x32x16_bf16(b0, q, p0, 0, 0, 0); p1 = __builtin_amdgcn_mfma_f32_32x32x16_bf16(b1, q, p1, 0, 0, 0); } }
 }
 __device__ __forceinline__ int v_st(int k, int c) { const int kk = (k & ~0xC) | ((k & 4) << 1) | ((k & 8) >> 1); return ((kk >> 3) * 4 + (c >> 5)) * 512 + ((kk & 7) * 32 + (c & 31)) * 2; }
 __device__ __forceinline__ int v_rd_base(int lane) { return ((lane & 3) << 3) | (((lane >> 2) & 3) << 6) | (((lane >> 4) & 1) << 5) | (((lane >> 5) & 1) << 8); }
@@ -319,12 +324,12 @@
 }
 
 constexpr int LDS_K_OFF = 2 * SHM_V, LDS_WS_OFF = LDS_K_OFF + 2 * 12 * 2048, LDS_TBL_OFF = LDS_WS_OFF + NW * 64 * 4, LDS_Q_OFF = LDS_TBL_OFF + ((TBLN * 4 + 15) / 16) * 16;
-static_assert(LDS_Q_OFF + NW * 4096 <= 131072, "attention LDS map");
+static_assert(LDS_Q_OFF + NW * 8192 <= 163840, "attention LDS map");
 
 template <int NDQ, int BIAS, int EPI, int SDEPTH, int NQL = 0>
 __device__ __forceinline__ void attn_unit(const bf16_t* __restrict__ Qb, int ldq, const bf16_t* __restrict__ Kh, int ldk, const bf16_t* __restrict__ K2, int ldk2,
                                           const bf16_t* __restrict__ Vh, int ldv, int kbeg, int nkeys, int q0, const float* __restrict__ tblg, float cb_lo, float cb_hi,
-                                          float C, float thr_raw, bf16_t* __restrict__ Obf, int ldo, float* __restrict__ tmp, float lam, const float* __restrict__ subln, float post, char* lds) {
+                                          bf16_t* __restrict__ Obf, int ldo, float* __restrict__ tmp, float lam, const float* __restrict__ subln, float post, char* lds) {
   constexpr int ROWB = NDQ * 32, SHM_K = 64 * ROWB;
   int tid_ = threadIdx.x; asm volatile("" : "+v"(tid_));
   const int tid = tid_, wid = tid >> 6, lane = tid & 63, r32 = lane & 31, hi = lane >> 5;
@@ -333,9 +338,9 @@
   float* tbl_l = (float*)(lds + LDS_TBL_OFF);
   __syncthreads();
   if constexpr (BIAS) { for (int i = tid; i < TBLN; i += 512) tbl_l[i] = tblg[i]; }
-  float m_reg = -1e30f, l_reg = 0; f32x16 o[4] = {}; bf16x8 qr[NDQ - NQL];
+  float mC = 0.f, l_reg = 0, nm_cur = 0.f; f32x16 o[4] = {}; f32x16 negm = {}; bf16x8 qr[NDQ - NQL];
   const bf16_t* Qw = Qb + (long)(wid * QBLK + r32) * ldq + hi * 8;
-  char* qls = lds + LDS_Q_OFF + wid * 4096 + lane * 16;
+  char* qls = lds + LDS_Q_OFF + wid * 8192 + lane * 16;
 #pragma unroll
   for (int d0 = 0; d0 < NDQ - NQL; ++d0) qr[d0] = *reinterpret_cast<const bf16x8*>(Qw + d0 * 16);
 #pragma unroll
@@ -358,33 +363,34 @@
     else asm volatile("s_waitcnt vmcnt(0)" ::: "memory"); } while (0)
 #define RESC(a) do { if (__any((a) < 1.f)) { if (hi == 0) al_l[r32] = (a); asm volatile("s_waitcnt lgkmcnt(0)" ::: "memory"); \
     _Pragma("unroll") for (int d = 0; d < 4; ++d) _Pragma("unroll") for (int r = 0; r < 16; ++r) o[d][r] *= al_l[crow(r, hi)]; } } while (0)
-#define BIASADD(P0, P1, kt0, CB) do { CB = 0.f; if constexpr (BIAS) { const int dlo_ = (kt0) - q0 - 255, dhi_ = (kt0) + 63 - q0; \
-    if (dlo_ >= 1024) CB = cb_hi; else if (dhi_ <= -1024) CB = cb_lo; \
-    else { const float* tb_ = tbl_l + ((kt0) - qlane + TOFF + 4 * hi); \
+#define BIASADD(P0, P1, kt0) do { if constexpr (BIAS) { const int dlo_ = (kt0) - q0 - 255, dhi_ = (kt0) + 63 - q0; \
+    if (!(dlo_ >= 1024) && !(dhi_ <= -1024)) { const float* tb_ = tbl_l + ((kt0) - qlane + TOFF + 4 * hi); \
       _Pragma("unroll") for (int r = 0; r < 16; ++r) { P0[r] += tb_[(r & 3) + 8 * (r >> 2)]; P1[r] += tb_[32 + (r & 3) + 8 * (r >> 2)]; } } } } while (0)
-  f32x16 pA0, pA1, pB0, pB1; float mnA, mnB, alA, alB, cbA, cbB; bf16x8 pa0, pa1, pa2, pa3; const int NT = nkeys / KVBLK;
+#define NEGM_UPD(kt0) do { float nmj_ = -mC; if constexpr (BIAS) { const int dlo_ = (kt0) - q0 - 255, dhi_ = (kt0) + 63 - q0; if (dlo_ >= 1024) nmj_ += cb_hi; else if (dhi_ <= -1024) nmj_ += cb_lo; } \
+    if (__any(nmj_ != nm_cur)) { nm_cur = nmj_; _Pragma("unroll") for (int r = 0; r < 16; ++r) negm[r] = nmj_; } } while (0)
+  f32x16 pA0, pA1, pB0, pB1; float alA, alB; bf16x8 pa0, pa1, pa2, pa3; const int NT = nkeys / KVBLK;
   constexpr int SE = 0, SO = SDEPTH - 1;
   SLOAD(SE, kbeg); asm volatile("s_waitcnt vmcnt(0)" ::: "memory"); SWRITE(0, SE); __syncthreads();
-  qkt<NDQ, NQL>(pA0, pA1, K_lds, qr, qls, r32, hi); BIASADD(pA0, pA1, kbeg, cbA); partialSM(pA0, pA1, m_reg, mnA, alA, C, thr_raw, cbA);
+  NEGM_UPD(kbeg); qkt<NDQ, NQL>(pA0, pA1, negm, K_lds, qr, qls, r32, hi); BIASADD(pA0, pA1, kbeg); partialSM<true>(pA0, pA1, mC, alA);
   SLOAD(SO, kbeg + KVBLK); if constexpr (SDEPTH == 2) { if (2 < NT) SLOAD(SE, kbeg + 2 * KVBLK); }
   SWAIT(); SWRITE(1, SO); __syncthreads();
   for (int j = 1; j + 1 < NT; j += 2) {
-    SBAR(); qkt<NDQ, NQL>(pB0, pB1, K_lds + SHM_K, qr, qls, r32, hi);
+    NEGM_UPD(kbeg + j * KVBLK); SBAR(); qkt<NDQ, NQL>(pB0, pB1, negm, K_lds + SHM_K, qr, qls, r32, hi);
     finishSM(pA0, pA1, alA, l_reg, pa0, pa1, pa2, pa3); SBAR();
     SLOAD(SO, kbeg + (j + SDEPTH) * KVBLK); SBAR();
-    pv_d0(o, vb0, pa0, pa1, pa2, pa3); BIASADD(pB0, pB1, kbeg + j * KVBLK, cbB); partialSM(pB0, pB1, m_reg, mnB, alB, C, thr_raw, cbB);
+    pv_d0(o, vb0, pa0, pa1, pa2, pa3); BIASADD(pB0, pB1, kbeg + j * KVBLK); partialSM<false>(pB0, pB1, mC, alB);
     __syncthreads(); SWAIT(); SWRITE(0, SE);
     RESC(alB); __syncthreads();
-    SBAR(); qkt<NDQ, NQL>(pA0, pA1, K_lds, qr, qls, r32, hi);
+    NEGM_UPD(kbeg + (j + 1) * KVBLK); SBAR(); qkt<NDQ, NQL>(pA0, pA1, negm, K_lds, qr, qls, r32, hi);
     finishSM(pB0, pB1, alB, l_reg, pa0, pa1, pa2, pa3); SBAR();
     if (SDEPTH == 1 || j + 3 < NT) SLOAD(SE, kbeg + (j + 1 + SDEPTH) * KVBLK); SBAR();
-    pv_d0(o, vb0 + (int)SHM_V, pa0, pa1, pa2, pa3); BIASADD(pA0, pA1, kbeg + (j + 1) * KVBLK, cbA); partialSM(pA0, pA1, m_reg, mnA, alA, C, thr_raw, cbA);
+    pv_d0(o, vb0 + (int)SHM_V, pa0, pa1, pa2, pa3); BIASADD(pA0, pA1, kbeg + (j + 1) * KVBLK); partialSM<false>(pA0, pA1, mC, alA);
     __syncthreads(); SWAIT(); SWRITE(1, SO);
     RESC(alA); __syncthreads();
   }
-  SBAR(); qkt<NDQ, NQL>(pB0, pB1, K_lds + SHM_K, qr, qls, r32, hi);
+  NEGM_UPD(kbeg + (NT - 1) * KVBLK); SBAR(); qkt<NDQ, NQL>(pB0, pB1, negm, K_lds + SHM_K, qr, qls, r32, hi);
   finishSM(pA0, pA1, alA, l_reg, pa0, pa1, pa2, pa3); SBAR();
-  pv_d0(o, vb0, pa0, pa1, pa2, pa3); BIASADD(pB0, pB1, kbeg + (NT - 1) * KVBLK, cbB); partialSM(pB0, pB1, m_reg, mnB, alB, C, thr_raw, cbB);
+  pv_d0(o, vb0, pa0, pa1, pa2, pa3); BIASADD(pB0, pB1, kbeg + (NT - 1) * KVBLK); partialSM<false>(pB0, pB1, mC, alB);
   __syncthreads(); RESC(alB);
   finishSM(pB0, pB1, alB, l_reg, pa0, pa1, pa2, pa3); SBAR();
   pv_d0(o, vb0 + (int)SHM_V, pa0, pa1, pa2, pa3);
@@ -424,12 +430,16 @@
 #undef SWAIT
 #undef RESC
 #undef BIASADD
-}
-}
-
-__device__ __forceinline__ void transpose_item(const float* __restrict__ W, int K, int N, bf16_t* __restrict__ WT, int k0, int n0, int drow0, LAS float* scr, int lane) {
-#pragma unroll 8
-    for (int i = 0; i < 32; ++i) { const int kk = 2 * i + (lane >> 5); scr[kk * 33 + (lane & 31)] = W[(size_t)(k0 + kk) * N + n0 + (lane & 31)]; }
+#undef NEGM_UPD
+}
+}
+
+__device__ __forceinline__ void transpose_item(const float* __restrict__ W, int K, int N, bf16_t* __restrict__ WT, int k0, int n0, int drow0, float wscale, LAS float* scr, int lane) {
+    float tv[32];
+#pragma unroll
+    for (int i = 0; i < 32; ++i) { const int kk = 2 * i + (lane >> 5); tv[i] = W[(size_t)(k0 + kk) * N + n0 + (lane & 31)]; }
+#pragma unroll
+    for (int i = 0; i < 32; ++i) { const int kk = 2 * i + (lane >> 5); scr[kk * 33 + (lane & 31)] = tv[i] * wscale; }
     asm volatile("s_waitcnt lgkmcnt(0)" ::: "memory");
     const int c = lane & 7;
 #pragma unroll
@@ -438,12 +448,16 @@
         *(u32x4*)(WT + (size_t)(drow0 + n) * K + k0 + 8 * c) = o; }
     asm volatile("s_waitcnt lgkmcnt(0)" ::: "memory");
 }
+constexpr float QS_A = 0.125f * 1.4426950408889634f, QS_B = 0.07216878364870322f * 1.4426950408889634f, QS_CD = 0.08838834764831845f * 1.4426950408889634f;
 template <int MODE>
 __device__ __forceinline__ void transpose_matrix(const float* __restrict__ W, int K, int N, bf16_t* __restrict__ WT, LAS float* scr, int lane, int gw, int NGW) {
     const int nblk = N / 32, nitems = (K / 64) * nblk;
     for (int it = gw; it < nitems; it += NGW) { const int kb = it / nblk, nb = it % nblk, n0 = 32 * nb; int drow0 = n0;
         if (MODE == 1) { const int c = n0 < FF ? n0 : n0 - FF; drow0 = 256 * (c / 128) + (c % 128) + (n0 < FF ? 0 : 128); }
-        transpose_item(W, K, N, WT, 64 * kb, n0, drow0, scr, lane); }
+        float wscale = 1.0f;
+        if (MODE == 2) { if (n0 < C_AK) wscale = QS_A; else if (n0 >= C_DQ && n0 < C_DK) wscale = QS_CD; }
+        if (MODE == 3) wscale = QS_B;
+        transpose_item(W, K, N, WT, 64 * kb, n0, drow0, wscale, scr, lane); }
 }
 __device__ __forceinline__ int t5_bucket(int d) {
     const int ret = d > 0 ? 16 : 0; const int n = d < 0 ? -d : d;
@@ -461,26 +475,40 @@
     for (int j = 0; j < 8; ++j) { const f32x4 gg = ((const f32x4*)g)[lane + 64 * j];
         u32x2 w; w.x = pk2(v[j].x * rs * gg.x, v[j].y * rs * gg.y); w.y = pk2(v[j].z * rs * gg.z, v[j].w * rs * gg.w); ((u32x2*)hrow)[lane + 64 * j] = w; }
 }
-__device__ __forceinline__ void norm_add_row(const float* __restrict__ yrow, const float* __restrict__ xirow, float* __restrict__ xorow, const float* __restrict__ gpost,
-                                             const float* __restrict__ gpre, bf16_t* __restrict__ hrow, int lane) {
-    f32x4 v[8]; float ss = 0.f;
-#pragma unroll
-    for (int j = 0; j < 8; ++j) { v[j] = ((const f32x4*)yrow)[lane + 64 * j]; ss += (v[j].x * v[j].x + v[j].y * v[j].y) + (v[j].z * v[j].z + v[j].w * v[j].w); }
-    const float rs = rsqrtf(wave_sum(ss) * (1.0f / DM) + EPS);
-    float ss2 = 0.f;
-#pragma unroll
-    for (int j = 0; j < 8; ++j) { const f32x4 gg = ((const f32x4*)gpost)[lane + 64 * j]; const f32x4 xx = ((const f32x4*)xirow)[lane + 64 * j];
-        v[j] = xx + v[j] * rs * gg; ((f32x4*)xorow)[lane + 64 * j] = v[j];
-        ss2 += (v[j].x * v[j].x + v[j].y * v[j].y) + (v[j].z * v[j].z + v[j].w * v[j].w); }
-    if (gpre) {
-        const float rs2 = rsqrtf(wave_sum(ss2) * (1.0f / DM) + EPS);
-#pragma unroll
-        for (int j = 0; j < 8; ++j) { const f32x4 gg = ((const f32x4*)gpre)[lane + 64 * j];
-            u32x2 w; w.x = pk2(v[j].x * rs2 * gg.x, v[j].y * rs2 * gg.y); w.y = pk2(v[j].z * rs2 * gg.z, v[j].w * rs2 * gg.w); ((u32x2*)hrow)[lane + 64 * j] = w; }
-    }
-}
-
-__device__ __forceinline__ void head_norm_axial(const bf16_t* __restrict__ src, bf16_t* __restrict__ dst, const float* __restrict__ g, const float* __restrict__ COS, const float* __restrict__ SIN, int row, int t) {
+template <int NR>
+__device__ __forceinline__ void norm_add_rows(const bf16_t* __restrict__ Yb, const float* xi, float* xo, const float* __restrict__ gpost,
+                                              const float* __restrict__ gpre, bf16_t* __restrict__ Hb, int row0, int rstride, int lane) {
+    u32x2 yb[NR][8]; f32x4 v[NR][8];
+#pragma unroll
+    for (int q = 0; q < NR; ++q) { const size_t ro = (size_t)(row0 + q * rstride) * DM;
+#pragma unroll
+        for (int j = 0; j < 8; ++j) yb[q][j] = ((const u32x2*)(Yb + ro))[lane + 64 * j];
+#pragma unroll
+        for (int j = 0; j < 8; ++j) v[q][j] = ((const f32x4*)(xi + ro))[lane + 64 * j]; }
+    f32x4 gp[8];
+#pragma unroll
+    for (int j = 0; j < 8; ++j) gp[j] = ((const f32x4*)gpost)[lane + 64 * j];
+#pragma unroll
+    for (int q = 0; q < NR; ++q) { const size_t ro = (size_t)(row0 + q * rstride) * DM;
+        f32x4 y[8]; float ss = 0.f;
+#pragma unroll
+        for (int j = 0; j < 8; ++j) { y[j].x = __uint_as_float(yb[q][j].x << 16); y[j].y = __uint_as_float(yb[q][j].x & 0xffff0000u); y[j].z = __uint_as_float(yb[q][j].y << 16); y[j].w = __uint_as_float(yb[q][j].y & 0xffff0000u);
+            ss += (y[j].x * y[j].x + y[j].y * y[j].y) + (y[j].z * y[j].z + y[j].w * y[j].w); }
+        const float rs = rsqrtf(wave_sum(ss) * (1.0f / DM) + EPS);
+        float ss2 = 0.f;
+#pragma unroll
+        for (int j = 0; j < 8; ++j) { v[q][j] = v[q][j] + y[j] * rs * gp[j]; ((f32x4*)(xo + ro))[lane + 64 * j] = v[q][j];
+            ss2 += (v[q][j].x * v[q][j].x + v[q][j].y * v[q][j].y) + (v[q][j].z * v[q][j].z + v[q][j].w * v[q][j].w); }
+        if (gpre) {
+            const float rs2 = rsqrtf(wave_sum(ss2) * (1.0f / DM) + EPS);
+#pragma unroll
+            for (int j = 0; j < 8; ++j) { const f32x4 gg = ((const f32x4*)gpre)[lane + 64 * j];
+                u32x2 w; w.x = pk2(v[q][j].x * rs2 * gg.x, v[q][j].y * rs2 * gg.y); w.y = pk2(v[q][j].z * rs2 * gg.z, v[q][j].w * rs2 * gg.w); ((u32x2*)(Hb + ro))[lane + 64 * j] = w; }
+        }
+    }
+}
+
+__device__ __forceinline__ void head_norm_axial(const bf16_t* __restrict__ src, bf16_t* __restrict__ dst, const float* __restrict__ g, const float* __restrict__ COS, const float* __restrict__ SIN, int row, int t, float oscale) {
     float v[8];
 #pragma unroll
     for (int s = 0; s < 4; ++s) { const unsigned w = *(const unsigned*)(src + 32 * s + 2 * t); v[2 * s] = bf2f((unsigned short)(w & 0xffff)); v[2 * s + 1] = bf2f((unsigned short)(w >> 16)); }
@@ -490,7 +518,7 @@
     ss += __shfl_xor(ss, 1); ss += __shfl_xor(ss, 2); ss += __shfl_xor(ss, 4); ss += __shfl_xor(ss, 8);
     const float rs = rsqrtf(ss * (1.0f / 128.0f) + EPS);
 #pragma unroll
-    for (int s = 0; s < 4; ++s) { v[2 * s] *= rs * g[32 * s + 2 * t]; v[2 * s + 1] *= rs * g[32 * s + 2 * t + 1]; }
+    for (int s = 0; s < 4; ++s) { v[2 * s] *= rs * oscale * g[32 * s + 2 * t]; v[2 * s + 1] *= rs * oscale * g[32 * s + 2 * t + 1]; }
     const int pr = row >> 6, pc = row & 63;
     float o[8];
 #pragma unroll
@@ -543,7 +571,7 @@
 #define QB ((bf16_t*)(ws + WS_QB))
 #define KVB ((bf16_t*)(ws + WS_KVB))
 #define MIX ((bf16_t*)(ws + WS_MIX))
-#define Y ((float*)(ws + WS_Y))
+#define Y ((bf16_t*)(ws + WS_Y))
 #define HID ((bf16_t*)(ws + WS_HID))
 #define TMP ((float*)(ws + WS_TMP))
 #define wl (ws + WS_W + (size_t)l * LW)
@@ -557,8 +585,8 @@
     if PHON(0) {
         LAS float* scr = (LAS float*)(ldsl + wave * 16384);
         for (int l = 0; l < DEPTH; ++l) {
-            transpose_matrix<0>(w_in + (size_t)l * DM * NPROJ, DM, NPROJ, (bf16_t*)(wl + W_IN), scr, lane, gw, NGW);
-            transpose_matrix<0>(mla_w_uq + (size_t)l * 512 * 768, 512, 768, (bf16_t*)(wl + W_UQ), scr, lane, gw, NGW);
+            transpose_matrix<2>(w_in + (size_t)l * DM * NPROJ, DM, NPROJ, (bf16_t*)(wl + W_IN), scr, lane, gw, NGW);
+            transpose_matrix<3>(mla_w_uq + (size_t)l * 512 * 768, 512, 768, (bf16_t*)(wl + W_UQ), scr, lane, gw, NGW);
             transpose_matrix<0>(mla_w_ukv + (size_t)l * 256 * 1024, 256, 1024, (bf16_t*)(wl + W_UKV), scr, lane, gw, NGW);
             transpose_matrix<0>(w_out + (size_t)l * DM * DM, DM, DM, (bf16_t*)(wl + W_OUT), scr, lane, gw, NGW);
             transpose_matrix<1>(w_gate_up + (size_t)l * DM * NGU, DM, NGU, (bf16_t*)(wl + W_GU), scr, lane, gw, NGW);
@@ -568,9 +596,9 @@
         }
         const int gt = bid * 512 + tid, NT_ = G * 512;
         for (int i = gt; i < 4 * TBLN; i += NT_) { const int h = i / TBLN, d = (i % TBLN) - TOFF; const int b = t5_bucket(d);
-            TBLA[i] = rel_bias[b * 8 + h] * 8.0f;
+            TBLA[i] = rel_bias[b * 8 + h] * 1.4426950408889634f;
             const int n = d < 0 ? -d : d; int mult = (n <= 64 ? 1 : 0) + (((n & 3) == 0 && n <= 256) ? 1 : 0) + (((n & 15) == 0 && n <= 1024) ? 1 : 0);
-            TBLD[i] = mult ? (rel_bias[b * 8 + 4 + h] + logf((float)mult)) * 11.313708498984761f : -1e30f; }
+            TBLD[i] = mult ? (rel_bias[b * 8 + 4 + h] + logf((float)mult)) * 1.4426950408889634f : -1e30f; }
         for (int i = gt; i < S * 32; i += NT_) { const int pos = i >> 5, f = i & 31;
             const float inv = (float)pow(10000.0, -(double)(2 * f) / 64.0); const float ang = (float)pos * inv;
             COS[i] = (float)cos((double)ang); SIN[i] = (float)sin((double)ang); }
@@ -584,7 +612,7 @@
 
     for (int l = 0; l < DEPTH; ++l) {
         PH_BEGIN
-        if PHON(1) { pg8::Gemm g{H, (const bf16_t*)(wl + W_IN), S, LDP, DM}; pg8::StaticOrder So; So.init(S, LDP, G, bid);
+        if PHON(1) for (int rep_ = 0; rep_ < MK_DUP_GEMM; ++rep_) { pg8::Gemm g{H, (const bf16_t*)(wl + W_IN), S, LDP, DM}; pg8::StaticOrder So; So.init(S, LDP, G, bid);
           pg8::EpiBf16 E{PROJ, LDP};
           pg8::gemm_phase<pg8::EpiBf16, pg8::StaticOrder, true, true>(ldsl, g, So, E); }
         PH_END
@@ -611,9 +639,9 @@
             if (lane < 32) { const float x1 = bf2f(pr[C_BKPE + lane]), x2 = bf2f(pr[C_BKPE + 32 + lane]); const float c = COS[row * 32 + lane], s = SIN[row * 32 + lane];
               KPE[(size_t)row * 64 + lane] = (bf16_t)f2bf(x1 * c - x2 * s); KPE[(size_t)row * 64 + 32 + lane] = (bf16_t)f2bf(x2 * c + x1 * s); }
             { const int hd = lane >> 4, t = lane & 15;
-              head_norm_axial(pr + C_CQ + hd * 128, QC + (size_t)row * 512 + hd * 128, gqa_q_norm + l * 128, COS, SIN, row, t);
+              head_norm_axial(pr + C_CQ + hd * 128, QC + (size_t)row * 512 + hd * 128, gqa_q_norm + l * 128, COS, SIN, row, t, QS_CD);
               const int hk = hd & 1;
-              if (lane < 32) head_norm_axial(pr + C_CK + hk * 128, KC + (size_t)row * 256 + hk * 128, gqa_k_norm + l * 128, COS, SIN, row, t); }
+              if (lane < 32) head_norm_axial(pr + C_CK + hk * 128, KC + (size_t)row * 256 + hk * 128, gqa_k_norm + l * 128, COS, SIN, row, t, 1.0f); }
         }
         PH_END
         PH_BEGIN
@@ -633,58 +661,60 @@
         }
         PH_END
         PH_BEGIN
-        {
+        for (int rep_ = 0; rep_ < MK_DUP_ATT; ++rep_) {
             const float lam = PAR[l], lam_init = PAR[4 + l];
             const float L2E = 1.4426950408889634f;
             if PHON(6) for (int u = bid; u < 256; u += G) { const int xq = u & 7, hd = xq & 3, qb = (u >> 3) + 32 * (xq >> 2), q0 = qb * 256;
                 { const float sc = 0.125f; float* tmpu = TMP + (size_t)u * 256 * 128;
-                  const float cb_lo = rel_bias[15 * 8 + hd] * 8.0f, cb_hi = rel_bias[31 * 8 + hd] * 8.0f;
+                  const float cb_lo = rel_bias[15 * 8 + hd] * L2E, cb_hi = rel_bias[31 * 8 + hd] * L2E;
                   att::attn_unit<4, 1, 1, 1>(PROJ + (size_t)q0 * LDP + C_AQ + hd * 128, LDP, PROJ + C_AK + hd * 128, LDP, nullptr, 0, PROJ + C_AV + hd * 128, LDP,
-                                           0, S, q0, TBLA + hd * TBLN, cb_lo, cb_hi, sc * L2E, 8.0f / sc, nullptr, 0, tmpu, 0.f, nullptr, 0.f, (char*)lds);
+                                           0, S, q0, TBLA + hd * TBLN, cb_lo, cb_hi, nullptr, 0, tmpu, 0.f, nullptr, 0.f, (char*)lds);
                   att::attn_unit<4, 1, 2, 1>(PROJ + (size_t)q0 * LDP + C_AQ + hd * 128 + 64, LDP, PROJ + C_AK + hd * 128 + 64, LDP, nullptr, 0, PROJ + C_AV + hd * 128, LDP,
-                                           0, S, q0, TBLA + hd * TBLN, cb_lo, cb_hi, sc * L2E, 8.0f / sc, MIX + (size_t)q0 * DM + hd * 128, DM, tmpu, lam, diff_subln + l * 128, 1.0f - lam_init, (char*)lds); }
+                                           0, S, q0, TBLA + hd * TBLN, cb_lo, cb_hi, MIX + (size_t)q0 * DM + hd * 128, DM, tmpu, lam, diff_subln + l * 128, 1.0f - lam_init, (char*)lds); }
             }
             if PHON(7) for (int u = bid; u < 256; u += G) { const int xq = u & 7, hd = xq & 3, qb = (u >> 3) + 32 * (xq >> 2), q0 = qb * 256;
                 { const float sc = 0.07216878364870322f;
-                  att::attn_unit<12, 0, 0, 1, 4>(QB + (size_t)q0 * 768 + hd * 192, 768, KVB + hd * 256, 1024, KPE, 64, KVB + hd * 256 + 128, 1024,
-                                            0, S, q0, nullptr, 0.f, 0.f, sc * L2E, 8.0f / sc, MIX + (size_t)q0 * DM + 512 + hd * 128, DM, nullptr, 0.f, nullptr, 0.f, (char*)lds); }
+                  att::attn_unit<12, 0, 0, 1, 8>(QB + (size_t)q0 * 768 + hd * 192, 768, KVB + hd * 256, 1024, KPE, 64, KVB + hd * 256 + 128, 1024,
+                                            0, S, q0, nullptr, 0.f, 0.f, MIX + (size_t)q0 * DM + 512 + hd * 128, DM, nullptr, 0.f, nullptr, 0.f, (char*)lds); }
             }
             if PHON(8) for (int u = bid; u < 256; u += G) { const int xq = u & 7, hd = xq & 3, qb = (u >> 3) + 32 * (xq >> 2), q0 = qb * 256;
                 { const float sc = 0.08838834764831845f;
                   att::attn_unit<8, 0, 0, 1>(QC + (size_t)q0 * 512 + hd * 128, 512, KC + (hd >> 1) * 128, 256, nullptr, 0, PROJ + C_CV + (hd >> 1) * 128, LDP,
-                                           0, S, q0, nullptr, 0.f, 0.f, sc * L2E, 8.0f / sc, MIX + (size_t)q0 * DM + 1024 + hd * 128, DM, nullptr, 0.f, nullptr, 0.f, (char*)lds); }
+                                           0, S, q0, nullptr, 0.f, 0.f, MIX + (size_t)q0 * DM + 1024 + hd * 128, DM, nullptr, 0.f, nullptr, 0.f, (char*)lds); }
             }
             if PHON(9) for (int u = bid; u < 256; u += G) { const int xq = u & 7, hd = xq & 3, qb = (u >> 3) + 32 * (xq >> 2), q0 = qb * 256;
                 { const float sc = 0.08838834764831845f;
                   const int kb = q0 - 1024 < 0 ? 0 : q0 - 1024, ke = q0 + 256 + 1024 > S ? S : q0 + 256 + 1024;
                   att::attn_unit<8, 1, 0, 1>(PROJ + (size_t)q0 * LDP + C_DQ + hd * 128, LDP, PROJ + C_DK + hd * 128, LDP, nullptr, 0, PROJ + C_DV + hd * 128, LDP,
-                                           kb, ke - kb, q0, TBLD + hd * TBLN, 0.f, 0.f, sc * L2E, 8.0f / sc, MIX + (size_t)q0 * DM + 1536 + hd * 128, DM, nullptr, 0.f, nullptr, 0.f, (char*)lds); }
+                                           kb, ke - kb, q0, TBLD + hd * TBLN, 0.f, 0.f, MIX + (size_t)q0 * DM + 1536 + hd * 128, DM, nullptr, 0.f, nullptr, 0.f, (char*)lds); }
             }
             __syncthreads();
         }
         PH_END
         PH_BEGIN
-        if PHON(10) { pg8::Gemm g{MIX, (const bf16_t*)(wl + W_OUT), S, DM, DM}; pg8::StaticOrder So; So.init(S, DM, G, bid);
-          pg8::EpiF32 E{Y, DM};
-          pg8::gemm_phase<pg8::EpiF32, pg8::StaticOrder, true, true>(ldsl, g, So, E); }
-        PH_END
-        PH_BEGIN
-        if PHON(11) for (int row = gw; row < S; row += NGW)
-            norm_add_row(Y + (size_t)row * DM, (l == 0 ? x_in : xres) + (size_t)row * DM, xres + (size_t)row * DM, norm_mix_post + l * DM, norm_ffn_pre + l * DM, H + (size_t)row * DM, lane);
-        PH_END
-        PH_BEGIN
-        if PHON(12) { pg8::Gemm g{H, (const bf16_t*)(wl + W_GU), S, NGU, DM}; pg8::StaticOrder So; So.init(S, NGU, G, bid);
+        if PHON(10) for (int rep_ = 0; rep_ < MK_DUP_GEMM; ++rep_) { pg8::Gemm g{MIX, (const bf16_t*)(wl + W_OUT), S, DM, DM}; pg8::StaticOrder So; So.init(S, DM, G, bid);
+          pg8::EpiBf16 E{Y, DM};
+          pg8::gemm_phase<pg8::EpiBf16, pg8::StaticOrder, true, true>(ldsl, g, So, E); }
+        PH_END
+        PH_BEGIN
+        if PHON(11) { int row = gw;
+            for (; row + NGW < S; row += 2 * NGW) norm_add_rows<2>(Y, (l == 0 ? x_in : xres), xres, norm_mix_post + l * DM, norm_ffn_pre + l * DM, H, row, NGW, lane);
+            for (; row < S; row += NGW) norm_add_rows<1>(Y, (l == 0 ? x_in : xres), xres, norm_mix_post + l * DM, norm_ffn_pre + l * DM, H, row, NGW, lane); }
+        PH_END
+        PH_BEGIN
+        if PHON(12) for (int rep_ = 0; rep_ < MK_DUP_GEMM; ++rep_) { pg8::Gemm g{H, (const bf16_t*)(wl + W_GU), S, NGU, DM}; pg8::StaticOrder So; So.init(S, NGU, G, bid);
           pg8::EpiSwiGLU E{HID, FF};
           pg8::gemm_phase<pg8::EpiSwiGLU, pg8::StaticOrder, true, true>(ldsl, g, So, E); }
         PH_END
         PH_BEGIN
-        if PHON(13) { pg8::Gemm g{HID, (const bf16_t*)(wl + W_D), S, DM, FF}; pg8::StaticOrder So; So.init(S, DM, G, bid);
-          pg8::EpiF32 E{Y, DM};
-          pg8::gemm_phase<pg8::EpiF32, pg8::StaticOrder, true, true>(ldsl, g, So, E); }
-        PH_END
-        PH_BEGIN
-        if PHON(14) for (int row = gw; row < S; row += NGW)
-            norm_add_row(Y + (size_t)row * DM, xres + (size_t)row * DM, xres + (size_t)row * DM, norm_ffn_post + l * DM, (l + 1 < DEPTH) ? norm_mix_pre + (l + 1) * DM : nullptr, H + (size_t)row * DM, lane);
+        if PHON(13) for (int rep_ = 0; rep_ < MK_DUP_GEMM; ++rep_) { pg8::Gemm g{HID, (const bf16_t*)(wl + W_D), S, DM, FF}; pg8::StaticOrder So; So.init(S, DM, G, bid);
+          pg8::EpiBf16 E{Y, DM};
+          pg8::gemm_phase<pg8::EpiBf16, pg8::StaticOrder, true, true>(ldsl, g, So, E); }
+        PH_END
+        PH_BEGIN
+        if PHON(14) { int row = gw; const float* gnext = (l + 1 < DEPTH) ? norm_mix_pre + (l + 1) * DM : nullptr;
+            for (; row + NGW < S; row += 2 * NGW) norm_add_rows<2>(Y, xres, xres, norm_ffn_post + l * DM, gnext, H, row, NGW, lane);
+            for (; row < S; row += NGW) norm_add_rows<1>(Y, xres, xres, norm_ffn_post + l * DM, gnext, H, row, NGW, lane); }
         PH_END
     }
 #undef PH_BEGIN
```

Result: faster. 16.28 ms (-2.6%).
